# Performance work log

Hardware: AMD Instinct MI355X
Metric: run time of the kernel (lower is better)

## Reference

```python
import math
import jax, jax.numpy as jnp
from jax import lax
import numpy as np


D_MODEL = 1024
BATCH = 8
SEQ = 4096
DEPTH = 2

EXPAND = 2
D_INNER = EXPAND * D_MODEL
N_MEM = 256
EPS = 1e-6
NEG = -1e30
BIG = 1e30

POOL_WINDOWS = (2, 4, 8, 16)
POOL_WIDTH = 3 * D_INNER // 8
POOL_GROUP = POOL_WIDTH // len(POOL_WINDOWS)

RET_HEADS = 4
RET_DK = 128
RET_DV = 192
RET_CHUNK = 128
ROPE_BASE = 10000.0

MEM_HEADS = 4
MEM_DH = 128
MEM_WIDTH = MEM_HEADS * MEM_DH

NSA_HEADS = 12
NSA_KV = 2
NSA_HPG = NSA_HEADS // NSA_KV
NSA_DH = 128
CMP_BLOCK = 32
CMP_STRIDE = 16
CMP_HIDDEN = 256
SLC_BLOCK = 64
SLC_TOPK = 8
WINDOW = 512
NSA_QBLOCK = 32

REL_BUCKETS = 32
REL_MAX_DIST = 128

EVEN_SPLITS = (POOL_WIDTH, RET_HEADS * RET_DK, RET_HEADS * RET_DK, RET_HEADS * RET_DV, MEM_WIDTH, D_INNER)
ODD_SPLITS = (NSA_HEADS * NSA_DH,) + (NSA_KV * NSA_DH,) * 6 + (3 * NSA_HEADS, MEM_WIDTH, D_INNER)
EVEN_COLS = sum(EVEN_SPLITS)
ODD_COLS = sum(ODD_SPLITS)


def rmsnorm(x, g):
    xf = x.astype(jnp.float32)
    y = xf * lax.rsqrt(jnp.mean(xf * xf, axis=-1, keepdims=True) + EPS)
    return (y * g.astype(jnp.float32)).astype(x.dtype)


def split_cols(z, sizes):
    return jnp.split(z, np.cumsum(sizes)[:-1].tolist(), axis=-1)


def t5_bucket(rel):
    n = jnp.maximum(rel, 0)
    max_exact = REL_BUCKETS // 2
    nf = jnp.maximum(n, 1).astype(jnp.float32)
    large = max_exact + (jnp.log(nf / max_exact) / math.log(REL_MAX_DIST / max_exact)
                         * (REL_BUCKETS - max_exact)).astype(jnp.int32)
    large = jnp.minimum(large, REL_BUCKETS - 1)
    return jnp.where(n < max_exact, n, large)


def pool_mixer(u, w_grp, scale):
    B_, S, W = u.shape
    uf = u.astype(jnp.float32)
    cs = jnp.concatenate([jnp.zeros((B_, 1, W), jnp.float32), jnp.cumsum(uf, axis=1)], axis=1)
    t = jnp.arange(S)
    outs = []
    for gi, w in enumerate(POOL_WINDOWS):
        sl = slice(gi * POOL_GROUP, (gi + 1) * POOL_GROUP)
        lo = jnp.maximum(t + 1 - w, 0)
        cnt = (t + 1 - lo).astype(jnp.float32)[None, :, None]
        outs.append((cs[:, 1:, sl] - cs[:, lo, sl]) / cnt - uf[..., sl])
    pooled = jnp.stack(outs, axis=2)
    y = jnp.einsum('bsgc,gcd->bsgd', pooled, w_grp.astype(jnp.float32)).reshape(B_, S, W)
    return y * scale.astype(jnp.float32)


def rotary(x):
    S, Dh = x.shape[-2], x.shape[-1]
    half = Dh // 2
    inv = ROPE_BASE ** (-jnp.arange(half, dtype=jnp.float32) / half)
    ang = jnp.arange(S, dtype=jnp.float32)[:, None] * inv[None, :]
    cos, sin = jnp.cos(ang), jnp.sin(ang)
    x1 = x[..., :half].astype(jnp.float32)
    x2 = x[..., half:].astype(jnp.float32)
    return jnp.concatenate([x1 * cos - x2 * sin, x1 * sin + x2 * cos], axis=-1)


def retention(q, k, v):
    B_, S, _ = q.shape
    H, C = RET_HEADS, RET_CHUNK
    N = S // C
    qh = rotary(q.reshape(B_, S, H, RET_DK).transpose(0, 2, 1, 3)) * (RET_DK ** -0.5)
    kh = rotary(k.reshape(B_, S, H, RET_DK).transpose(0, 2, 1, 3))
    vh = v.reshape(B_, S, H, RET_DV).transpose(0, 2, 1, 3).astype(jnp.float32)
    log_g = jnp.log(1.0 - jnp.exp2(-5.0 - jnp.arange(H, dtype=jnp.float32)))
    n = jnp.arange(C, dtype=jnp.float32)
    diff = n[:, None] - n[None, :]
    decay_in = jnp.where(diff >= 0, jnp.exp(log_g[:, None, None] * jnp.maximum(diff, 0.0)), 0.0)
    xi = jnp.exp(log_g[:, None] * (n + 1.0))
    zeta = jnp.exp(log_g[:, None] * (C - 1.0 - n))
    g_chunk = jnp.exp(log_g * C)
    qc = qh.reshape(B_, H, N, C, RET_DK)
    kc = kh.reshape(B_, H, N, C, RET_DK)
    vc = vh.reshape(B_, H, N, C, RET_DV)
    att = jnp.einsum('bhncd,bhnmd->bhncm', qc, kc) * decay_in[None, :, None]
    o_inner = jnp.einsum('bhncm,bhnmv->bhncv', att, vc)
    kv = jnp.einsum('bhnmd,bhnmv->bhndv', kc * zeta[None, :, None, :, None], vc)

    def step(R, kv_n):
        return R * g_chunk[None, :, None, None] + kv_n, R

    _, R_prev = lax.scan(step, jnp.zeros((B_, H, RET_DK, RET_DV), jnp.float32), kv.transpose(2, 0, 1, 3, 4))
    R_prev = R_prev.transpose(1, 2, 0, 3, 4)
    o_cross = jnp.einsum('bhncd,bhndv->bhncv', qc * xi[None, :, None, :, None], R_prev)
    o = (o_inner + o_cross).reshape(B_, H, S, RET_DV)
    mu = jnp.mean(o, axis=-1, keepdims=True)
    var = jnp.mean((o - mu) ** 2, axis=-1, keepdims=True)
    o = (o - mu) * lax.rsqrt(var + EPS)
    return o.transpose(0, 2, 1, 3).reshape(B_, S, H * RET_DV)


def mem_attention(xq, mem_n, w_mem_kv):
    B_, S, _ = xq.shape
    M = mem_n.shape[1]
    mk, mv = jnp.split(mem_n @ w_mem_kv, 2, axis=-1)
    mk = mk.reshape(B_, M, MEM_HEADS, MEM_DH)
    mv = mv.reshape(B_, M, MEM_HEADS, MEM_DH)
    qh = xq.reshape(B_, S, MEM_HEADS, MEM_DH).astype(jnp.float32) * (MEM_DH ** -0.5)
    p = jax.nn.softmax(jnp.einsum('bshd,bmhd->bhsm', qh, mk), axis=-1)
    o = jnp.einsum('bhsm,bmhd->bshd', p, mv)
    return o.reshape(B_, S, MEM_WIDTH)


def compress(k, pe, w1, b1, w2):
    B_, S = k.shape[:2]
    n_cmp = (S - CMP_BLOCK) // CMP_STRIDE + 1
    idx = jnp.arange(n_cmp)[:, None] * CMP_STRIDE + jnp.arange(CMP_BLOCK)[None, :]
    blocks = k[:, idx] + pe[:, None, :]
    flat = blocks.transpose(0, 1, 3, 2, 4).reshape(B_, n_cmp, NSA_KV, CMP_BLOCK * NSA_DH)
    return jax.nn.silu(flat @ w1 + b1) @ w2


def cmp_to_slc_matrix(n_cmp, n_slc):
    cst = np.arange(n_cmp)[:, None] * CMP_STRIDE
    sst = np.arange(n_slc)[None, :] * SLC_BLOCK
    ov = np.clip(np.minimum(cst + CMP_BLOCK, sst + SLC_BLOCK) - np.maximum(cst, sst), 0, None)
    return jnp.asarray(ov / CMP_STRIDE, dtype=jnp.float32)


def nsa_attention(q, kc, vc, ks, vs, kw, vw, gate_logits, cmp_pe, cmp_w1, cmp_b1, cmp_w2, rel_bias):
    B_, S = q.shape[:2]
    QB = NSA_QBLOCK
    qh = q.reshape(B_, S, NSA_KV, NSA_HPG, NSA_DH).transpose(0, 2, 3, 1, 4).astype(jnp.float32) * (NSA_DH ** -0.5)

    def kv_heads(t):
        return t.reshape(B_, S, NSA_KV, NSA_DH)

    kcmp = compress(kv_heads(kc), cmp_pe[0], cmp_w1[0], cmp_b1[0], cmp_w2[0]).transpose(0, 2, 1, 3)
    vcmp = compress(kv_heads(vc), cmp_pe[1], cmp_w1[1], cmp_b1[1], cmp_w2[1]).transpose(0, 2, 1, 3)
    n_cmp = kcmp.shape[2]
    n_slc = S // SLC_BLOCK
    kslc = kv_heads(ks).reshape(B_, n_slc, SLC_BLOCK, NSA_KV, NSA_DH).transpose(0, 3, 1, 2, 4)
    vslc = kv_heads(vs).reshape(B_, n_slc, SLC_BLOCK, NSA_KV, NSA_DH).transpose(0, 3, 1, 2, 4)
    pad = ((0, 0), (0, 0), (WINDOW, 0), (0, 0))
    kwin = jnp.pad(kv_heads(kw).transpose(0, 2, 1, 3), pad)
    vwin = jnp.pad(kv_heads(vw).transpose(0, 2, 1, 3), pad)
    gates = jax.nn.sigmoid(gate_logits.astype(jnp.float32)).reshape(B_, S, 3, NSA_KV, NSA_HPG).transpose(0, 2, 3, 4, 1)
    overlap = cmp_to_slc_matrix(n_cmp, n_slc)
    cend = jnp.arange(n_cmp) * CMP_STRIDE + CMP_BLOCK - 1
    table = rel_bias.astype(jnp.float32)
    table_g = table.reshape(REL_BUCKETS, NSA_KV, NSA_HPG)
    k_sel = min(SLC_TOPK, n_slc)
    b_idx = jnp.arange(B_)[:, None, None, None]
    g_idx = jnp.arange(NSA_KV)[None, :, None, None]

    def head_bias(rel):
        return table[t5_bucket(rel)].transpose(2, 0, 1).reshape(NSA_KV, NSA_HPG, rel.shape[0], rel.shape[1])

    def masked_softmax(s, mask):
        return jax.nn.softmax(jnp.where(mask, s, NEG), axis=-1)

    def block(s0):
        tpos = s0 + jnp.arange(QB)
        qb = lax.dynamic_slice_in_dim(qh, s0, QB, axis=3)
        gb = lax.dynamic_slice_in_dim(gates, s0, QB, axis=4)
        rel_c = tpos[:, None] - cend[None, :]
        sc = jnp.einsum('bghqd,bgjd->bghqj', qb, kcmp) + head_bias(rel_c)
        pc = masked_softmax(sc, rel_c >= 0) * (tpos >= CMP_BLOCK - 1).astype(jnp.float32)[:, None]
        oc = jnp.einsum('bghqj,bgjd->bghqd', pc, vcmp)
        imp = jnp.einsum('bghqj,js->bgqs', pc, overlap)
        sblk = jnp.arange(n_slc)[None, :]
        cur = (tpos // SLC_BLOCK)[:, None]
        forced = (sblk == 0) | (sblk == cur) | (sblk == cur - 1)
        future = sblk * SLC_BLOCK > tpos[:, None]
        imp = jnp.where(forced, BIG, jnp.where(future, -BIG, imp))
        _, sel = lax.top_k(imp, k_sel)
        kg = kslc[b_idx, g_idx, sel].reshape(B_, NSA_KV, QB, k_sel * SLC_BLOCK, NSA_DH)
        vg = vslc[b_idx, g_idx, sel].reshape(B_, NSA_KV, QB, k_sel * SLC_BLOCK, NSA_DH)
        kpos_s = (sel[..., None] * SLC_BLOCK + jnp.arange(SLC_BLOCK)).reshape(B_, NSA_KV, QB, k_sel * SLC_BLOCK)
        rel_s = tpos[None, None, :, None] - kpos_s
        bias_s = table_g[t5_bucket(rel_s), g_idx].transpose(0, 1, 4, 2, 3)
        ss = jnp.einsum('bghqd,bgqkd->bghqk', qb, kg) + bias_s
        ps = masked_softmax(ss, (rel_s >= 0)[:, :, None])
        osel = jnp.einsum('bghqk,bgqkd->bghqd', ps, vg)
        kwb = lax.dynamic_slice_in_dim(kwin, s0, WINDOW + QB, axis=2)
        vwb = lax.dynamic_slice_in_dim(vwin, s0, WINDOW + QB, axis=2)
        kpos_w = s0 - WINDOW + jnp.arange(WINDOW + QB)
        rel_w = tpos[:, None] - kpos_w[None, :]
        mask_w = (rel_w >= 0) & (rel_w < WINDOW) & (kpos_w >= 0)[None, :]
        sw = jnp.einsum('bghqd,bgkd->bghqk', qb, kwb) + head_bias(rel_w)
        pw = masked_softmax(sw, mask_w)
        ow = jnp.einsum('bghqk,bgkd->bghqd', pw, vwb)
        return gb[:, 0, ..., None] * oc + gb[:, 1, ..., None] * osel + gb[:, 2, ..., None] * ow

    outs = lax.map(block, jnp.arange(S // QB) * QB)
    return outs.transpose(1, 0, 4, 2, 3, 5).reshape(B_, S, NSA_HEADS * NSA_DH)


def even_layer(h, mem_n, g, w_in, pool_w, pool_scale, w_mem_kv, w_out):
    u = rmsnorm(h, g)
    za, rq, rk, rv, xq, gate = split_cols(u @ w_in, EVEN_SPLITS)
    a = pool_mixer(za, pool_w, pool_scale)
    r = retention(rq, rk, rv)
    m = mem_attention(xq, mem_n, w_mem_kv)
    y = jnp.concatenate([a, r, m], axis=-1) * jax.nn.silu(gate.astype(jnp.float32))
    return h + (y @ w_out).astype(h.dtype)


def odd_layer(h, mem_n, g, w_in, cmp_pe, cmp_w1, cmp_b1, cmp_w2, w_mem_kv, w_out, rel_bias):
    u = rmsnorm(h, g)
    q, kc, vc, ks, vs, kw, vw, gl, xq, gate = split_cols(u @ w_in, ODD_SPLITS)
    c = nsa_attention(q, kc, vc, ks, vs, kw, vw, gl, cmp_pe, cmp_w1, cmp_b1, cmp_w2, rel_bias)
    m = mem_attention(xq, mem_n, w_mem_kv)
    y = jnp.concatenate([c, m], axis=-1) * jax.nn.silu(gate.astype(jnp.float32))
    return h + (y @ w_out).astype(h.dtype)


def setup_inputs(seed: int = 0) -> dict:
    key = jax.random.key(seed)
    ks = jax.random.split(key, 20)
    n_even = (DEPTH + 1) // 2
    n_odd = DEPTH // 2

    def nrm(k, shape, scale):
        return scale * jax.random.normal(k, shape, jnp.float32)

    return {
        'x': nrm(ks[0], (BATCH, SEQ, D_MODEL), 1.0),
        'mem': nrm(ks[1], (BATCH, N_MEM, D_MODEL), 1.0),
        'norm_g': 1.0 + nrm(ks[2], (DEPTH, D_MODEL), 0.05),
        'final_g': 1.0 + nrm(ks[3], (D_MODEL,), 0.05),
        'mem_norm_g': 1.0 + nrm(ks[4], (D_MODEL,), 0.05),
        'rel_bias': nrm(ks[5], (REL_BUCKETS, NSA_HEADS), 0.5),
        'ev_w_in': nrm(ks[6], (n_even, D_MODEL, EVEN_COLS), D_MODEL ** -0.5),
        'ev_pool_w': nrm(ks[7], (n_even, len(POOL_WINDOWS), POOL_GROUP, POOL_GROUP), POOL_GROUP ** -0.5),
        'ev_pool_scale': 1.0 + nrm(ks[8], (n_even, POOL_WIDTH), 0.1),
        'ev_w_mem_kv': nrm(ks[9], (n_even, D_MODEL, 2 * MEM_WIDTH), D_MODEL ** -0.5),
        'ev_w_out': nrm(ks[10], (n_even, D_INNER, D_MODEL), D_INNER ** -0.5),
        'od_w_in': nrm(ks[11], (n_odd, D_MODEL, ODD_COLS), D_MODEL ** -0.5),
        'od_cmp_pe': nrm(ks[12], (n_odd, 2, CMP_BLOCK, NSA_DH), 0.1),
        'od_cmp_w1': nrm(ks[13], (n_odd, 2, CMP_BLOCK * NSA_DH, CMP_HIDDEN), (CMP_BLOCK * NSA_DH) ** -0.5),
        'od_cmp_b1': nrm(ks[14], (n_odd, 2, CMP_HIDDEN), 0.01),
        'od_cmp_w2': nrm(ks[15], (n_odd, 2, CMP_HIDDEN, NSA_DH), CMP_HIDDEN ** -0.5),
        'od_w_mem_kv': nrm(ks[16], (n_odd, D_MODEL, 2 * MEM_WIDTH), D_MODEL ** -0.5),
        'od_w_out': nrm(ks[17], (n_odd, D_INNER, D_MODEL), D_INNER ** -0.5),
    }


def reference(x, mem, norm_g, final_g, mem_norm_g, rel_bias, ev_w_in, ev_pool_w, ev_pool_scale, ev_w_mem_kv, ev_w_out,
              od_w_in, od_cmp_pe, od_cmp_w1, od_cmp_b1, od_cmp_w2, od_w_mem_kv, od_w_out):
    mem_n = rmsnorm(mem, mem_norm_g)
    h = x
    for i in range(DEPTH):
        j = i // 2
        if i % 2 == 0:
            h = even_layer(h, mem_n, norm_g[i], ev_w_in[j], ev_pool_w[j], ev_pool_scale[j], ev_w_mem_kv[j], ev_w_out[j])
        else:
            h = odd_layer(h, mem_n, norm_g[i], od_w_in[j], od_cmp_pe[j], od_cmp_w1[j], od_cmp_b1[j], od_cmp_w2[j],
                          od_w_mem_kv[j], od_w_out[j], rel_bias)
    return rmsnorm(h, final_g)
```

## Files before the change

kernel.hip:

```cpp
#include <hip/hip_runtime.h>
#include <hip/hip_cooperative_groups.h>
#include <cstdio>
#include <cstdint>
namespace cg = cooperative_groups;

#define LAS __attribute__((address_space(3)))
#define GAS __attribute__((address_space(1)))
typedef unsigned short bf16_t;
typedef short bf16x8 __attribute__((ext_vector_type(8)));
typedef short s16x4 __attribute__((ext_vector_type(4)));
typedef float f32x4 __attribute__((ext_vector_type(4)));
typedef float f32x16 __attribute__((ext_vector_type(16)));
typedef unsigned u32x4 __attribute__((ext_vector_type(4)));
typedef unsigned u32x2 __attribute__((ext_vector_type(2)));

constexpr int BATCH = 8, SEQ = 4096, DM = 1024, MTOK = BATCH * SEQ, NMEM = 256, DIN = 2048;
constexpr float EPS = 1e-6f;
constexpr float LOG2E = 1.4426950408889634f;
constexpr int EV_LD = 5120, EV_ZA = 0, EV_RQ = 768, EV_RK = 1280, EV_RV = 1792, EV_XQ = 2560, EV_G = 3072;
constexpr int OD_LD = 5632, OD_N = 5888, OD_COLS = 5668, OD_Q = 0, OD_KC = 1536, OD_VC = 1792, OD_KS = 2048, OD_VS = 2304, OD_KW = 2560, OD_VW = 2816, OD_XQ = 3072, OD_G = 3584;
constexpr int GATE_LD = 40;
constexpr size_t MiB = 1u << 20;
constexpr size_t WS_CTL = 0, CTL_BYTES = 1 * MiB;
constexpr size_t WS_W0 = 1 * MiB;
constexpr size_t WS_W1 = WS_W0 + (size_t)EV_LD * DM * 2;
constexpr size_t WS_WO0 = WS_W1 + (size_t)OD_N * DM * 2;
constexpr size_t WS_WO1 = WS_WO0 + (size_t)DM * DIN * 2;
constexpr size_t WS_WM0 = WS_WO1 + (size_t)DM * DIN * 2;
constexpr size_t WS_WM1 = WS_WM0 + (size_t)DM * DM * 2;
constexpr size_t WS_WC1 = WS_WM1 + (size_t)DM * DM * 2;
constexpr size_t WS_WC2 = WS_WC1 + (size_t)2 * 256 * 4096 * 2;
constexpr size_t WS_WP = WS_WC2 + (size_t)2 * 128 * 256 * 2;
constexpr size_t WS_WEND = WS_WP + (size_t)4 * 192 * 192 * 2;
static_assert(WS_WEND <= 41 * MiB, "weights");
constexpr size_t WS_MEMN = 41 * MiB, WS_MKV0 = 45 * MiB, WS_MKV1 = 49 * MiB;
constexpr size_t WS_ROPE = 53 * MiB;
constexpr size_t WS_PART = 55 * MiB;
constexpr size_t WS_MISC = 57 * MiB;
constexpr size_t WS_Z = 58 * MiB;
constexpr size_t WS_R = 410 * MiB;
constexpr size_t WS_GATES = WS_R + 64 * MiB;
constexpr size_t WS_KCMP = WS_R + 70 * MiB, WS_VCMP = WS_R + 71 * MiB;
constexpr size_t WS_END = 506 * MiB;

constexpr int RING_BYTES = 131072, RSTD_OFF = RING_BYTES, RSTD_BYTES = 12 * 1024, MISC_OFF = RSTD_OFF + RSTD_BYTES, LDS_BYTES = 147456;

__device__ __forceinline__ unsigned f2bf(float f) { unsigned u = __builtin_bit_cast(unsigned, f); return (u + 0x7fffu + ((u >> 16) & 1u)) >> 16; }
__device__ __forceinline__ unsigned pk2(float lo, float hi) { return f2bf(lo) | (f2bf(hi) << 16); }
__device__ __forceinline__ float bf2f(unsigned short b) { return __builtin_bit_cast(float, (unsigned)b << 16); }
__device__ __forceinline__ unsigned cvt_pk_bf16(float lo, float hi) { unsigned r; asm volatile("v_cvt_pk_bf16_f32 %0, %1, %2" : "=v"(r) : "v"(lo), "v"(hi)); return r; }
__device__ __forceinline__ float wave_sum(float v) {
#pragma unroll
    for (int o = 1; o < 64; o <<= 1) v += __shfl_xor(v, o);
    return v;
}
__device__ __forceinline__ float fast_sigmoid(float v) { return __builtin_amdgcn_rcpf(1.f + __builtin_amdgcn_exp2f(-v * LOG2E)); }
#define LDS_WAIT() asm volatile("s_waitcnt lgkmcnt(0)" ::: "memory")
#define VM_WAIT() asm volatile("s_waitcnt vmcnt(0)" ::: "memory")

#define XB_TMO      128
#define XB_XCNT(j)  (256  + 64 * (j))
#define XB_XSUB(j)  (1280 + 64 * (j))
#define XB_XGEN(j)  (2304 + 64 * (j))
#define XB_TOP      3328
#define XB_TOPGEN   3392
#define XCD_BAR_WORDS 3456
#define XB_SPIN_CAP (1u << 18)
__device__ __forceinline__ unsigned xb_ld(unsigned* p)              { return __hip_atomic_load(p, __ATOMIC_RELAXED, __HIP_MEMORY_SCOPE_AGENT); }
__device__ __forceinline__ unsigned xb_add(unsigned* p, unsigned v) { return __hip_atomic_fetch_add(p, v, __ATOMIC_RELAXED, __HIP_MEMORY_SCOPE_AGENT); }
__device__ __forceinline__ unsigned xb_xcc_id() { return (unsigned)__builtin_amdgcn_s_getreg((3 << 11) | 20) & 0xFu; }
#define XB_SPIN(cond, bar) do { unsigned _sp = 0; while (cond) { __builtin_amdgcn_s_sleep(1); \
    if ((++_sp & 255u) == 0u) { if (xb_ld(&(bar)[XB_TMO])) break; if (_sp > XB_SPIN_CAP) { atomicAdd(&(bar)[XB_TMO], 1u); break; } } } } while (0)
struct XcdBarrier { unsigned* bar; unsigned x; volatile LAS unsigned* st; };
__device__ __forceinline__ XcdBarrier xcd_barrier_post(unsigned* bar, volatile LAS unsigned* st) {
    XcdBarrier b; b.bar = bar; b.x = xb_xcc_id(); b.st = st;
    if (threadIdx.x == 0) (void)xb_add(&bar[XB_XCNT(b.x)], 1u);
    return b;
}
__device__ __forceinline__ void xcd_barrier_complete(unsigned* bar, unsigned x, unsigned& nloc, unsigned& nx) {
    const unsigned G = gridDim.x * gridDim.y * gridDim.z;
    unsigned sum, cnt, mine, sp = 0u;
    for (;;) {
        sum = 0u; cnt = 0u; mine = 0u;
#pragma unroll
        for (unsigned j = 0; j < 16; ++j) { const unsigned c = xb_ld(&bar[XB_XCNT(j)]); sum += c; cnt += (c > 0u) ? 1u : 0u; mine = (j == x) ? c : mine; }
        if (sum == G) break;
        __builtin_amdgcn_s_sleep(1);
        if ((++sp & 255u) == 0u) { if (xb_ld(&bar[XB_TMO])) break; if (sp > XB_SPIN_CAP) { atomicAdd(&bar[XB_TMO], 1u); break; } }
    }
    nloc = mine > 0u ? mine : 1u; nx = cnt > 0u ? cnt : 1u;
}
__device__ __forceinline__ void xcd_barrier(const XcdBarrier& b) {
    asm volatile("s_waitcnt vmcnt(0)" ::: "memory");
    __syncthreads();
    if (threadIdx.x == 0) {
        unsigned* bar = b.bar;
        __builtin_amdgcn_s_waitcnt(0);
        unsigned nloc = b.st[0], nx = b.st[1];
        if (nloc == 0u) { xcd_barrier_complete(bar, b.x, nloc, nx); b.st[0] = nloc; b.st[1] = nx; }
        const unsigned old = xb_add(&bar[XB_XSUB(b.x)], 1u);
        const unsigned gen = old / nloc;
        if (old + 1u == (gen + 1u) * nloc) {
            __builtin_amdgcn_fence(__ATOMIC_RELEASE, "agent");
            asm volatile("s_waitcnt vmcnt(0)" ::: "memory");
            const unsigned og = xb_add(&bar[XB_TOP], 1u);
            const unsigned tg = og / nx;
            if (og + 1u == (tg + 1u) * nx) xb_add(&bar[XB_TOPGEN], 1u);
            else XB_SPIN(xb_ld(&bar[XB_TOPGEN]) == tg, bar);
            __builtin_amdgcn_fence(__ATOMIC_ACQUIRE, "agent");
            xb_add(&bar[XB_XGEN(b.x)], 1u);
            asm volatile("s_waitcnt vmcnt(0)" ::: "memory");
        } else {
            XB_SPIN(xb_ld(&bar[XB_XGEN(b.x)]) == gen, bar);
            __builtin_amdgcn_fence(__ATOMIC_ACQUIRE, "agent");
            asm volatile("s_waitcnt vmcnt(0)" ::: "memory");
        }
    }
    __syncthreads();
}

namespace pg8 {
constexpr int BM = 256, BK = 64, HALF = 128, HTB = HALF * BK * 2, STAGE_BYTES = 8 * HTB, NXCD = 8, WGM = 8;
__host__ __device__ __forceinline__ int lds_byte(int r, int c) { const int st = (r >> 4) * 2 + (c >> 5), rr = r & 15, cc = c & 31, ob = rr * 64 + cc * 2; return st * 1024 + (ob ^ (((ob >> 9) & 1) << 5)); }
__host__ __device__ __forceinline__ void stage_rc(int b, int& R, int& C) { const int st = b / 1024, sb = b % 1024, swz = sb ^ (((sb >> 9) & 1) << 5); R = (st >> 1) * 16 + swz / 64; C = (st & 1) * 32 + (swz % 64) / 2; }
__host__ __device__ __forceinline__ int perm32(int rho) { const int n = rho >> 4, i = rho & 15; return 8 * (i >> 2) + 4 * n + (i & 3); }
struct Unit { int pm, pn, idx; };
struct Gemm { const bf16_t* A; const bf16_t* Bt; int M, N, K, lda; };
struct StaticOrder {
    int nM, nN, nwg, G, c;
    __device__ void init(int M, int N, int G_, int c_) { nM = M / BM; nN = N / BM; nwg = nM * nN; G = G_; c = c_; }
    __device__ bool next(int i, Unit& u) const {
        const long L = (long)i * G + c; if (L >= nwg) return false;
        int wgid = (int)L; { const int q = nwg / NXCD, r = nwg % NXCD, xcd = wgid % NXCD, off = wgid / NXCD; wgid = (xcd < r ? xcd * (q + 1) : r * (q + 1) + (xcd - r) * q) + off; }
        const int nig = WGM * nN, gid = wgid / nig, fm = gid * WGM, gsz = (nM - fm) < WGM ? (nM - fm) : WGM;
        u.pm = fm + ((wgid % nig) % gsz); u.pn = (wgid % nig) / gsz; u.idx = i; return true;
    }
};
template <class Epi>
__device__ __forceinline__ void gemm_phase(LAS unsigned char* lds, const Gemm g, const StaticOrder& S, const Epi& E) {
    const int tid = threadIdx.x, wid = __builtin_amdgcn_readfirstlane(tid >> 6), lane = tid & 63, wr = wid >> 2, wc = wid & 3, fr = lane & 15, fq = lane >> 4;
    const int K = g.K, nt = K / BK, lda = g.lda;
    unsigned voffA[2], voffB[2];
#pragma unroll
    for (int i = 0; i < 2; ++i) { int R, C; stage_rc(tid * 16 + i * 8192, R, C); const int Rb = (R & ~31) + perm32(R & 31);
        voffA[i] = (unsigned)(R * lda + C) * 2u; voffB[i] = (unsigned)(Rb * K + C) * 2u; }
    const size_t kstep = (size_t)(BK * 2);
    const size_t hstepA = (size_t)HALF * lda * 2, hstepB = (size_t)HALF * K * 2;
    const size_t tstepA = 2 * hstepA, tstepB = 2 * hstepB;
    const unsigned ldsw = (unsigned)wid * 1024u;
    const int aoff = lds_byte(wr * 64 + fr, fq * 8), boff = lds_byte(wc * 32 + fr, fq * 8);
#define PG8_SA(b, h) (((b) * 2 + (h)) * HTB)
#define PG8_SB(b, h) ((4 + (b) * 2 + (h)) * HTB)
#define PG8_STAGE(bufoff, gbase, voff) do { _Pragma("unroll") for (int _i = 0; _i < 2; ++_i) \
        __builtin_amdgcn_global_load_lds((const unsigned*)((const char*)(gbase) + (voff)[_i]), (LAS unsigned*)(lds + (bufoff) + ldsw + _i * 8192), 16, 0, 0); } while (0)
#define PG8_LDA(dst, b, h) do { _Pragma("unroll") for (int m = 0; m < 4; ++m) _Pragma("unroll") for (int k = 0; k < 2; ++k) dst[m][k] = *(const LAS bf16x8*)(lds + PG8_SA(b, h) + aoff + m * 2048 + k * 1024); } while (0)
#define PG8_LDB(dst, b, h) do { _Pragma("unroll") for (int n = 0; n < 2; ++n) _Pragma("unroll") for (int k = 0; k < 2; ++k) dst[n][k] = *(const LAS bf16x8*)(lds + PG8_SB(b, h) + boff + n * 2048 + k * 1024); } while (0)
#define PG8_MMA(ai, bj, At, Bt) do { __builtin_amdgcn_s_setprio(1); _Pragma("unroll") for (int m = 0; m < 4; ++m) _Pragma("unroll") for (int n = 0; n < 2; ++n) _Pragma("unroll") for (int k = 0; k < 2; ++k) \
        acc[ai][bj][m][n] = __builtin_amdgcn_mfma_f32_16x16x32_bf16(Bt[n][k], At[m][k], acc[ai][bj][m][n], 0, 0, 0); __builtin_amdgcn_s_setprio(0); } while (0)
#define PG8_WAIT_V(n) asm volatile("s_waitcnt vmcnt(" #n ")" ::: "memory")
#define PG8_WAIT_L(n) asm volatile("s_waitcnt lgkmcnt(" #n ")" ::: "memory")
#define PG8_BAR __builtin_amdgcn_s_barrier()
#define PG8_SCHED __builtin_amdgcn_sched_barrier(0)
    Unit cur, nxt; int ui = 0;
    if (!S.next(0, cur)) return;
    f32x4 acc[2][2][4][2];
#pragma unroll
    for (int a = 0; a < 2; ++a)
#pragma unroll
        for (int b = 0; b < 2; ++b)
#pragma unroll
            for (int m = 0; m < 4; ++m)
#pragma unroll
                for (int n = 0; n < 2; ++n) acc[a][b][m][n] = (f32x4){0.f, 0.f, 0.f, 0.f};
    bf16x8 At[4][2], B0[2][2], B1[2][2];
    const char* cA = (const char*)g.A + (size_t)cur.pm * tstepA; const char* cB = (const char*)g.Bt + (size_t)cur.pn * tstepB;
    PG8_STAGE(PG8_SB(0, 0), cB, voffB); PG8_STAGE(PG8_SB(0, 1), cB + hstepB, voffB); PG8_STAGE(PG8_SA(0, 0), cA, voffA); PG8_STAGE(PG8_SA(0, 1), cA + hstepA, voffA);
    if (wr == 1) PG8_BAR;
    PG8_WAIT_V(2); PG8_BAR;
    PG8_STAGE(PG8_SB(1, 0), cB + kstep, voffB); PG8_STAGE(PG8_SA(1, 0), cA + kstep, voffA); PG8_STAGE(PG8_SB(1, 1), cB + hstepB + kstep, voffB);
    PG8_WAIT_V(6); PG8_BAR;
    for (;;) {
        const bool has_next = S.next(ui + 1, nxt);
        const char* nA = has_next ? (const char*)g.A + (size_t)nxt.pm * tstepA : cA; const char* nB = has_next ? (const char*)g.Bt + (size_t)nxt.pn * tstepB : cB;
        for (int t = 0; t < nt; t += 2) {
            const bool last = (t == nt - 2);
            const char* a1 = cA + (size_t)(t + 1) * kstep;
            const char* a2 = last ? nA : cA + (size_t)(t + 2) * kstep; const char* b2 = last ? nB : cB + (size_t)(t + 2) * kstep;
            const char* a3 = a2 + kstep; const char* b3 = b2 + kstep;
            PG8_LDB(B0, 0, 0); PG8_LDB(B1, 0, 1); PG8_SCHED; PG8_LDA(At, 0, 0); PG8_STAGE(PG8_SA(1, 1), a1 + hstepA, voffA);
            PG8_WAIT_V(8); PG8_WAIT_L(0); PG8_BAR; PG8_MMA(0, 0, At, B0); PG8_MMA(0, 1, At, B1); PG8_BAR; PG8_SCHED;
            PG8_LDA(At, 0, 1); PG8_STAGE(PG8_SB(0, 0), b2, voffB); PG8_STAGE(PG8_SB(0, 1), b2 + hstepB, voffB); PG8_STAGE(PG8_SA(0, 0), a2, voffA);
            PG8_WAIT_V(8); PG8_WAIT_L(0); PG8_BAR; PG8_MMA(1, 0, At, B0); PG8_MMA(1, 1, At, B1); PG8_BAR; PG8_SCHED;
            PG8_LDB(B0, 1, 0); PG8_LDB(B1, 1, 1); PG8_SCHED; PG8_LDA(At, 1, 0); PG8_STAGE(PG8_SA(0, 1), a2 + hstepA, voffA);
            PG8_WAIT_V(8); PG8_WAIT_L(0); PG8_BAR; PG8_MMA(0, 0, At, B0); PG8_MMA(0, 1, At, B1); PG8_BAR; PG8_SCHED;
            PG8_LDA(At, 1, 1); PG8_STAGE(PG8_SB(1, 0), b3, voffB); PG8_STAGE(PG8_SB(1, 1), b3 + hstepB, voffB); PG8_STAGE(PG8_SA(1, 0), a3, voffA);
            PG8_WAIT_V(8); PG8_WAIT_L(0); PG8_BAR; PG8_MMA(1, 0, At, B0); PG8_MMA(1, 1, At, B1); PG8_BAR; PG8_SCHED;
        }
        if (wr == 0) PG8_BAR;
        E(acc, cur, wr, wc, fr, fq);
        if (!has_next) break;
#pragma unroll
        for (int a = 0; a < 2; ++a)
#pragma unroll
            for (int b = 0; b < 2; ++b)
#pragma unroll
                for (int m = 0; m < 4; ++m)
#pragma unroll
                    for (int n = 0; n < 2; ++n) acc[a][b][m][n] = (f32x4){0.f, 0.f, 0.f, 0.f};
        cur = nxt; cA = nA; cB = nB; ++ui;
        if (wr == 1) PG8_BAR;
    }
    PG8_WAIT_V(0);
    PG8_BAR;
#undef PG8_SA
#undef PG8_SB
#undef PG8_STAGE
#undef PG8_LDA
#undef PG8_LDB
#undef PG8_MMA
#undef PG8_WAIT_V
#undef PG8_WAIT_L
#undef PG8_BAR
#undef PG8_SCHED
}
}

struct EpiIn {
    bf16_t* Z; int ldz; const LAS float* rstd; int pn_silu, pn_gate; float* gates; int zlo, zhi;
    __device__ __forceinline__ void operator()(const f32x4 (&acc)[2][2][4][2], const pg8::Unit& u, int wr, int wc, int fr, int fq) const {
        const int rl0 = wr * 64 + fr, col0 = u.pn * 256 + wc * 32 + 8 * fq;
        const bool is_gate = (u.pn == pn_gate), is_silu = (u.pn >= pn_silu) && !is_gate;
#pragma unroll
        for (int ai = 0; ai < 2; ++ai)
#pragma unroll
            for (int m = 0; m < 4; ++m) {
                const int rl = rl0 + ai * 128 + m * 16; const float rs = rstd[u.idx * 256 + rl]; const size_t row = (size_t)u.pm * 256 + rl;
#pragma unroll
                for (int bj = 0; bj < 2; ++bj) {
                    f32x4 v0 = acc[ai][bj][m][0] * rs, v1 = acc[ai][bj][m][1] * rs;
                    if (is_gate) {
                        const int c = wc * 32 + 8 * fq + bj * 128;
                        if (c < 36) { float* gp = gates + row * GATE_LD + c;
#pragma unroll
                            for (int j = 0; j < 4; ++j) { gp[j] = fast_sigmoid(v0[j]); if (c + 4 + j < 36) gp[4 + j] = fast_sigmoid(v1[j]); } }
                    } else {
                        if (is_silu) {
#pragma unroll
                            for (int j = 0; j < 4; ++j) { v0[j] = v0[j] * fast_sigmoid(v0[j]); v1[j] = v1[j] * fast_sigmoid(v1[j]); }
                            if (u.pn >= zlo && u.pn < zhi) { v0 = (f32x4){0.f, 0.f, 0.f, 0.f}; v1 = v0; }
                        }
                        u32x4 w; w.x = cvt_pk_bf16(v0[0], v0[1]); w.y = cvt_pk_bf16(v0[2], v0[3]); w.z = cvt_pk_bf16(v1[0], v1[1]); w.w = cvt_pk_bf16(v1[2], v1[3]);
                        *(u32x4*)(Z + row * ldz + col0 + bj * 128) = w;
                    }
                }
            }
    }
};
struct EpiBf {
    bf16_t* O; int ldc;
    __device__ __forceinline__ void operator()(const f32x4 (&acc)[2][2][4][2], const pg8::Unit& u, int wr, int wc, int fr, int fq) const {
        const int row0 = u.pm * 256 + wr * 64 + fr, col0 = u.pn * 256 + wc * 32 + 8 * fq;
#pragma unroll
        for (int ai = 0; ai < 2; ++ai)
#pragma unroll
            for (int m = 0; m < 4; ++m)
#pragma unroll
                for (int bj = 0; bj < 2; ++bj) {
                    const f32x4 v0 = acc[ai][bj][m][0], v1 = acc[ai][bj][m][1];
                    u32x4 w; w.x = cvt_pk_bf16(v0[0], v0[1]); w.y = cvt_pk_bf16(v0[2], v0[3]); w.z = cvt_pk_bf16(v1[0], v1[1]); w.w = cvt_pk_bf16(v1[2], v1[3]);
                    *(u32x4*)(O + (size_t)(row0 + ai * 128 + m * 16) * ldc + col0 + bj * 128) = w;
                }
    }
};
struct EpiOut {
    const float* base; float* out; bf16_t* hb; float* part;
    __device__ __forceinline__ void operator()(const f32x4 (&acc)[2][2][4][2], const pg8::Unit& u, int wr, int wc, int fr, int fq) const {
        const int row0 = u.pm * 256 + wr * 64 + fr, col0 = u.pn * 256 + wc * 32 + 8 * fq;
#pragma unroll
        for (int ai = 0; ai < 2; ++ai)
#pragma unroll
            for (int m = 0; m < 4; ++m) {
                const size_t row = (size_t)(row0 + ai * 128 + m * 16); float ss = 0.f;
#pragma unroll
                for (int bj = 0; bj < 2; ++bj) {
                    const size_t off = row * DM + col0 + bj * 128;
                    const f32x4 b0 = *(const f32x4*)(base + off), b1 = *(const f32x4*)(base + off + 4);
                    const f32x4 v0 = acc[ai][bj][m][0] + b0, v1 = acc[ai][bj][m][1] + b1;
                    *(f32x4*)(out + off) = v0; *(f32x4*)(out + off + 4) = v1;
                    u32x4 w; w.x = cvt_pk_bf16(v0[0], v0[1]); w.y = cvt_pk_bf16(v0[2], v0[3]); w.z = cvt_pk_bf16(v1[0], v1[1]); w.w = cvt_pk_bf16(v1[2], v1[3]);
                    *(u32x4*)(hb + off) = w;
                    ss += (v0[0] * v0[0] + v0[1] * v0[1]) + (v0[2] * v0[2] + v0[3] * v0[3]) + (v1[0] * v1[0] + v1[1] * v1[1]) + (v1[2] * v1[2] + v1[3] * v1[3]);
                }
                ss += __shfl_xor(ss, 16); ss += __shfl_xor(ss, 32);
                if (fq == 0) part[row * 16 + u.pn * 4 + wc] = ss;
            }
    }
};

struct Args { const float* in[18]; float* out; unsigned char* ws; int ph_lo, ph_hi; };
struct Frame {
    LAS unsigned char* lds; int tid, lane, wave, G, bid;
    unsigned char* ws;
};
#define KSWZ(row, colB) ((row) * 256 + ((colB) ^ (((row) & 7) << 4)))
#define SBAR() __builtin_amdgcn_sched_barrier(0)
__device__ __forceinline__ int crow(int r, int hi) { return (r & 3) + 8 * (r >> 2) + 4 * hi; }
template <int NCB> __device__ __forceinline__ int v_st(int k, int c) { const int kk = (k & ~0xC) | ((k & 4) << 1) | ((k & 8) >> 1); return ((kk >> 3) * NCB + (c >> 5)) * 512 + ((kk & 7) * 32 + (c & 31)) * 2; }
__device__ __forceinline__ int v_rd_base(int lane) { return ((lane & 3) << 3) | (((lane >> 2) & 3) << 6) | (((lane >> 4) & 1) << 5) | (((lane >> 5) & 1) << 8); }
template <int OFF> __device__ __forceinline__ s16x4 tr_read(int vb) { s16x4 r; asm volatile("ds_read_b64_tr_b16 %0, %1 offset:%2" : "=&v"(r) : "v"(vb), "i"(OFF) : "memory"); return r; }
__device__ __forceinline__ int lds_addr(const LAS void* p) { return (int)(unsigned)(size_t)p; }
__device__ __forceinline__ void qkt(f32x16& p0, f32x16& p1, const LAS char* Ks, const bf16x8* qr, int r32, int hi) {
    p0 = f32x16{}; p1 = f32x16{};
#pragma unroll
    for (int d0 = 0; d0 < 8; ++d0) { const int cb = (d0 * 16 + hi * 8) * 2;
        const bf16x8 b0 = *(const LAS bf16x8*)(Ks + KSWZ(r32, cb));
        const bf16x8 b1 = *(const LAS bf16x8*)(Ks + KSWZ(32 + r32, cb));
        p0 = __builtin_amdgcn_mfma_f32_32x32x16_bf16(b0, qr[d0], p0, 0, 0, 0);
        p1 = __builtin_amdgcn_mfma_f32_32x32x16_bf16(b1, qr[d0], p1, 0, 0, 0); }
}
__device__ __forceinline__ void pack_p(const f32x16& p0, const f32x16& p1, bf16x8& pa0, bf16x8& pa1, bf16x8& pa2, bf16x8& pa3) {
#define PK4(P, BASE, OUT) do { unsigned a0 = cvt_pk_bf16(P[BASE + 0], P[BASE + 1]), a1 = cvt_pk_bf16(P[BASE + 2], P[BASE + 3]);   \
    unsigned b0 = cvt_pk_bf16(P[BASE + 4], P[BASE + 5]), b1 = cvt_pk_bf16(P[BASE + 6], P[BASE + 7]);                              \
    auto r0 = __builtin_amdgcn_permlane32_swap(a0, b0, false, false); auto r1 = __builtin_amdgcn_permlane32_swap(a1, b1, false, false); \
    u32x4 w = {r0[0], r1[0], r0[1], r1[1]}; OUT = __builtin_bit_cast(bf16x8, w); } while (0)
    PK4(p0, 0, pa0); PK4(p0, 8, pa1); PK4(p1, 0, pa2); PK4(p1, 8, pa3);
#undef PK4
}
__device__ __forceinline__ float xhalf_max(float v) { auto rr = __builtin_amdgcn_permlane32_swap(__float_as_uint(v), __float_as_uint(v), false, false); return fmaxf(__uint_as_float(rr[0]), __uint_as_float(rr[1])); }
__device__ __forceinline__ float xhalf_sum(float v) { auto rr = __builtin_amdgcn_permlane32_swap(__float_as_uint(v), __float_as_uint(v), false, false); return __uint_as_float(rr[0]) + __uint_as_float(rr[1]); }
template <int ND> __device__ __forceinline__ void softmax_step(f32x16& p0, f32x16& p1, float& m, float& l, f32x16 (&o)[ND]) {
    float pmax = p0[0];
#pragma unroll
    for (int r = 1; r < 16; ++r) pmax = fmaxf(pmax, p0[r]);
#pragma unroll
    for (int r = 0; r < 16; ++r) pmax = fmaxf(pmax, p1[r]);
    pmax = xhalf_max(pmax);
    const float mn = fmaxf(m, pmax);
    const float alpha = __builtin_amdgcn_exp2f(m - mn);
    m = mn;
    float ps = 0.f;
#pragma unroll
    for (int r = 0; r < 16; ++r) { p0[r] = __builtin_amdgcn_exp2f(p0[r] - mn); ps += p0[r]; }
#pragma unroll
    for (int r = 0; r < 16; ++r) { p1[r] = __builtin_amdgcn_exp2f(p1[r] - mn); ps += p1[r]; }
    ps = xhalf_sum(ps);
    l = l * alpha + ps;
    if (__any(alpha != 1.f)) {
#pragma unroll
        for (int d = 0; d < ND; ++d)
#pragma unroll
            for (int r = 0; r < 16; ++r) o[d][r] *= alpha;
    }
}
template <int NCB, int D0> __device__ __forceinline__ void pv_one(f32x16& od, int vb, bf16x8 pa0, bf16x8 pa1, bf16x8 pa2, bf16x8 pa3) {
    constexpr int KS = NCB * 1024, HF = NCB * 512, B0 = D0 * 512;
    const s16x4 l0 = tr_read<B0>(vb), h0 = tr_read<B0 + HF>(vb), l1 = tr_read<B0 + KS>(vb), h1 = tr_read<B0 + KS + HF>(vb);
    const s16x4 l2 = tr_read<B0 + 2 * KS>(vb), h2 = tr_read<B0 + 2 * KS + HF>(vb), l3 = tr_read<B0 + 3 * KS>(vb), h3 = tr_read<B0 + 3 * KS + HF>(vb);
    asm volatile("s_waitcnt lgkmcnt(0)" ::: "memory"); SBAR();
#define PKV(L, H) (bf16x8){L[0], L[1], L[2], L[3], H[0], H[1], H[2], H[3]}
    od = __builtin_amdgcn_mfma_f32_32x32x16_bf16(PKV(l0, h0), pa0, od, 0, 0, 0);
    od = __builtin_amdgcn_mfma_f32_32x32x16_bf16(PKV(l1, h1), pa1, od, 0, 0, 0);
    od = __builtin_amdgcn_mfma_f32_32x32x16_bf16(PKV(l2, h2), pa2, od, 0, 0, 0);
    od = __builtin_amdgcn_mfma_f32_32x32x16_bf16(PKV(l3, h3), pa3, od, 0, 0, 0);
#undef PKV
}
template <int NCB> __device__ __forceinline__ void pv_all(f32x16 (&o)[NCB], int vb, bf16x8 pa0, bf16x8 pa1, bf16x8 pa2, bf16x8 pa3) {
    pv_one<NCB, 0>(o[0], vb, pa0, pa1, pa2, pa3); pv_one<NCB, 1>(o[1], vb, pa0, pa1, pa2, pa3); pv_one<NCB, 2>(o[2], vb, pa0, pa1, pa2, pa3); pv_one<NCB, 3>(o[3], vb, pa0, pa1, pa2, pa3);
    if constexpr (NCB == 6) { pv_one<NCB, 4>(o[4], vb, pa0, pa1, pa2, pa3); pv_one<NCB, 5>(o[5], vb, pa0, pa1, pa2, pa3); }
}
struct KReg { bf16x8 a, b; };
template <int NCB> struct VReg { bf16x8 v[NCB == 4 ? 2 : 3]; };
__device__ __forceinline__ void k_load(KReg& s, const bf16_t* kp, size_t ld, int tid) { const int sr = tid >> 4, sc = (tid & 15) * 8;
    s.a = *(const bf16x8*)(kp + (size_t)sr * ld + sc); s.b = *(const bf16x8*)(kp + (size_t)(32 + sr) * ld + sc); }
__device__ __forceinline__ void k_write(LAS char* Kl, const KReg& s, int tid) { const int sr = tid >> 4, kc = (tid & 15) * 16;
    *(LAS bf16x8*)(Kl + KSWZ(sr, kc)) = s.a; *(LAS bf16x8*)(Kl + KSWZ(32 + sr, kc)) = s.b; }
template <int NCB> __device__ __forceinline__ void v_load(VReg<NCB>& s, const bf16_t* vp, size_t ld, int tid) {
    if constexpr (NCB == 4) { const int sr = tid >> 4, sc = (tid & 15) * 8; s.v[0] = *(const bf16x8*)(vp + (size_t)sr * ld + sc); s.v[1] = *(const bf16x8*)(vp + (size_t)(32 + sr) * ld + sc); }
    else {
#pragma unroll
        for (int i = 0; i < 3; ++i) { const int id = tid + 512 * i, row = id / 24, c = (id % 24) * 8; s.v[i] = *(const bf16x8*)(vp + (size_t)row * ld + c); } }
}
template <int NCB> __device__ __forceinline__ void v_write(LAS char* Vl, const VReg<NCB>& s, int tid) {
    if constexpr (NCB == 4) { const int sr = tid >> 4, sc = (tid & 15) * 8; *(LAS bf16x8*)(Vl + v_st<4>(sr, sc)) = s.v[0]; *(LAS bf16x8*)(Vl + v_st<4>(32 + sr, sc)) = s.v[1]; }
    else {
#pragma unroll
        for (int i = 0; i < 3; ++i) { const int id = tid + 512 * i, row = id / 24, c = (id % 24) * 8; *(LAS bf16x8*)(Vl + v_st<6>(row, c)) = s.v[i]; } }
}
__device__ __forceinline__ void q_load(bf16x8 (&qr)[8], const bf16_t* qrow  , int hi) {
#pragma unroll
    for (int d0 = 0; d0 < 8; ++d0) qr[d0] = *(const bf16x8*)(qrow + d0 * 16 + hi * 8);
}
template <int ND> __device__ __forceinline__ void store_y(bf16_t* yrow, const f32x16 (&o)[ND], float sc, int hi) {
#pragma unroll
    for (int d0 = 0; d0 < ND; ++d0)
#pragma unroll
        for (int rg = 0; rg < 4; ++rg) { u32x2* p = (u32x2*)(yrow + 32 * d0 + 8 * rg + 4 * hi); const u32x2 g = *p;
            const float g0 = __builtin_bit_cast(float, g.x << 16), g1 = __builtin_bit_cast(float, g.x & 0xffff0000u), g2 = __builtin_bit_cast(float, g.y << 16), g3 = __builtin_bit_cast(float, g.y & 0xffff0000u);
            u32x2 w; w.x = cvt_pk_bf16(o[d0][4 * rg] * sc * g0, o[d0][4 * rg + 1] * sc * g1); w.y = cvt_pk_bf16(o[d0][4 * rg + 2] * sc * g2, o[d0][4 * rg + 3] * sc * g3); *p = w; }
}

__device__ __forceinline__ void mem_attn_phase(const Frame& F, bf16_t* Z, int ldz, int xq_col, int y_col, const bf16_t* mkv, int unit_lo, int unit_step) {
    const int tid = F.tid, lane = F.lane, r32 = lane & 31, hi = lane >> 5, wave = F.wave;
    LAS char* Kl = (LAS char*)F.lds; LAS char* Vl = Kl + 32768;
    constexpr float C = 0.08838834764831845f * LOG2E;
    for (int u = unit_lo; u < BATCH * 4 * 16; u += unit_step) {
        const int b = u >> 6, head = (u >> 4) & 3, tb = u & 15;
        const size_t t = (size_t)b * SEQ + tb * 256 + wave * 32 + r32;
        bf16x8 qr[8]; q_load(qr, Z + t * ldz + xq_col + head * 128, hi);
        const bf16_t* kp = mkv + (size_t)b * NMEM * DM + head * 128; const bf16_t* vp = kp + 512;
        float m = -1e30f, l = 0.f; f32x16 o[4] = {};
        KReg ks; VReg<4> vs;
        k_load(ks, kp, DM, tid); v_load<4>(vs, vp, DM, tid); k_write(Kl, ks, tid); v_write<4>(Vl, vs, tid); __syncthreads();
        for (int j = 0; j < 4; ++j) {
            const int bo = (j & 1) * 16384;
            if (j + 1 < 4) { k_load(ks, kp + (size_t)(j + 1) * 64 * DM, DM, tid); v_load<4>(vs, vp + (size_t)(j + 1) * 64 * DM, DM, tid); }
            f32x16 p0, p1; qkt(p0, p1, Kl + bo, qr, r32, hi);
#pragma unroll
            for (int r = 0; r < 16; ++r) { p0[r] *= C; p1[r] *= C; }
            softmax_step<4>(p0, p1, m, l, o);
            bf16x8 pa0, pa1, pa2, pa3; pack_p(p0, p1, pa0, pa1, pa2, pa3);
            pv_all<4>(o, lds_addr(Vl + bo) + v_rd_base(lane), pa0, pa1, pa2, pa3);
            if (j + 1 < 4) { k_write(Kl + (bo ^ 16384), ks, tid); v_write<4>(Vl + (bo ^ 16384), vs, tid); }
            __syncthreads();
        }
        store_y<4>(Z + t * ldz + y_col + head * 128, o, 1.f / l, hi);
    }
}

__device__ __forceinline__ void pool_phase(const Frame& F, bf16_t* Z, const bf16_t* WP, const float* scale, int unit_lo, int unit_step) {
    const int tid = F.tid, lane = F.lane, r32 = lane & 31, hi = lane >> 5, wave = F.wave;
    LAS char* Wl = (LAS char*)F.lds;
    for (int u = unit_lo; u < BATCH * 16 * 4; u += unit_step) {
        const int g = u & 3, tb = (u >> 2) & 15, b = u >> 6;
        const int win = 2 << g;
        { const bf16_t* wsrc = WP + (size_t)g * 192 * 192;
#pragma unroll
          for (int i = 0; i < 9; ++i) { const int id = tid + 512 * i, row = id / 24, c = id % 24; *(LAS bf16x8*)(Wl + row * 400 + c * 16) = *(const bf16x8*)(wsrc + row * 192 + c * 8); } }
        __syncthreads();
        const int tloc = tb * 256 + wave * 32 + r32;
        const bf16_t* zrow = Z + ((size_t)b * SEQ + tloc) * EV_LD + EV_ZA + g * 192;
        const int cnt = (tloc + 1 < win) ? tloc + 1 : win; const float icnt = 1.0f / (float)cnt;
        f32x16 o[6] = {};
#pragma unroll 1
        for (int s = 0; s < 12; ++s) {
            const bf16_t* p = zrow + 16 * s + 8 * hi;
            float accv[8]; float cur[8];
            { const bf16x8 v = *(const bf16x8*)p;
#pragma unroll
              for (int j = 0; j < 8; ++j) { cur[j] = bf2f((unsigned short)v[j]); accv[j] = cur[j]; } }
            for (int i = 1; i < cnt; ++i) { const bf16x8 v = *(const bf16x8*)(p - (size_t)i * EV_LD);
#pragma unroll
              for (int j = 0; j < 8; ++j) accv[j] += bf2f((unsigned short)v[j]); }
            u32x4 w; w.x = cvt_pk_bf16(accv[0] * icnt - cur[0], accv[1] * icnt - cur[1]); w.y = cvt_pk_bf16(accv[2] * icnt - cur[2], accv[3] * icnt - cur[3]);
            w.z = cvt_pk_bf16(accv[4] * icnt - cur[4], accv[5] * icnt - cur[5]); w.w = cvt_pk_bf16(accv[6] * icnt - cur[6], accv[7] * icnt - cur[7]);
            const bf16x8 bfrag = __builtin_bit_cast(bf16x8, w);
#pragma unroll
            for (int ob = 0; ob < 6; ++ob) { const bf16x8 afrag = *(const LAS bf16x8*)(Wl + (32 * ob + r32) * 400 + (16 * s + 8 * hi) * 2);
                o[ob] = __builtin_amdgcn_mfma_f32_32x32x16_bf16(afrag, bfrag, o[ob], 0, 0, 0); }
        }
        bf16_t* yrow = Z + ((size_t)b * SEQ + tloc) * EV_LD + EV_G + g * 192; const float* sc = scale + g * 192;
#pragma unroll
        for (int ob = 0; ob < 6; ++ob)
#pragma unroll
            for (int rg = 0; rg < 4; ++rg) { const int c = 32 * ob + 8 * rg + 4 * hi; const f32x4 s4 = *(const f32x4*)(sc + c); u32x2* p = (u32x2*)(yrow + c); const u32x2 gg = *p;
                const float g0 = __builtin_bit_cast(float, gg.x << 16), g1 = __builtin_bit_cast(float, gg.x & 0xffff0000u), g2 = __builtin_bit_cast(float, gg.y << 16), g3 = __builtin_bit_cast(float, gg.y & 0xffff0000u);
                u32x2 w; w.x = cvt_pk_bf16(o[ob][4 * rg] * s4.x * g0, o[ob][4 * rg + 1] * s4.y * g1); w.y = cvt_pk_bf16(o[ob][4 * rg + 2] * s4.z * g2, o[ob][4 * rg + 3] * s4.w * g3); *p = w; }
        __syncthreads();
    }
}


constexpr int RET_KV_ELEMS = 192 * 128;
__device__ __forceinline__ float ret_log2_gamma(int h) { return log2f(1.0f - exp2f(-5.0f - (float)h)); }
__device__ __forceinline__ void ret_a_phase(const Frame& F, bf16_t* Z, const float* ropec, const float* ropes, float* kvT, int unit_lo, int unit_step) {
    const int tid = F.tid, lane = F.lane, wave = F.wave;
    LAS char* Kimg = (LAS char*)F.lds; LAS char* Vimg = Kimg + 32768;
    for (int u = unit_lo; u < BATCH * 4 * 32; u += unit_step) {
        const int b = u >> 7, h = (u >> 5) & 3, n = u & 31, c0 = n * 128;
        const float lgam = ret_log2_gamma(h);
#pragma unroll
        for (int i = 0; i < 2; ++i) {
            const int id = tid + 512 * i, m = id >> 3, c = id & 7, pos = c0 + m;
            bf16_t* row = Z + ((size_t)b * SEQ + pos) * EV_LD;
            const f32x4 ca = *(const f32x4*)(ropec + pos * 64 + 8 * c), cb = *(const f32x4*)(ropec + pos * 64 + 8 * c + 4);
            const f32x4 sa = *(const f32x4*)(ropes + pos * 64 + 8 * c), sb = *(const f32x4*)(ropes + pos * 64 + 8 * c + 4);
            float cs[8] = {ca.x, ca.y, ca.z, ca.w, cb.x, cb.y, cb.z, cb.w}, sn[8] = {sa.x, sa.y, sa.z, sa.w, sb.x, sb.y, sb.z, sb.w};
            const float zeta = exp2f((float)(127 - m) * lgam);
            { bf16_t* kp = row + EV_RK + h * 128 + 8 * c; const bf16x8 x1 = *(const bf16x8*)kp, x2 = *(const bf16x8*)(kp + 64);
              float o1[8], o2[8];
#pragma unroll
              for (int j = 0; j < 8; ++j) { const float a = bf2f((unsigned short)x1[j]), bb = bf2f((unsigned short)x2[j]); o1[j] = a * cs[j] - bb * sn[j]; o2[j] = a * sn[j] + bb * cs[j]; }
              u32x4 w1 = {cvt_pk_bf16(o1[0], o1[1]), cvt_pk_bf16(o1[2], o1[3]), cvt_pk_bf16(o1[4], o1[5]), cvt_pk_bf16(o1[6], o1[7])};
              u32x4 w2 = {cvt_pk_bf16(o2[0], o2[1]), cvt_pk_bf16(o2[2], o2[3]), cvt_pk_bf16(o2[4], o2[5]), cvt_pk_bf16(o2[6], o2[7])};
              *(u32x4*)kp = w1; *(u32x4*)(kp + 64) = w2;
              u32x4 z1 = {cvt_pk_bf16(o1[0] * zeta, o1[1] * zeta), cvt_pk_bf16(o1[2] * zeta, o1[3] * zeta), cvt_pk_bf16(o1[4] * zeta, o1[5] * zeta), cvt_pk_bf16(o1[6] * zeta, o1[7] * zeta)};
              u32x4 z2 = {cvt_pk_bf16(o2[0] * zeta, o2[1] * zeta), cvt_pk_bf16(o2[2] * zeta, o2[3] * zeta), cvt_pk_bf16(o2[4] * zeta, o2[5] * zeta), cvt_pk_bf16(o2[6] * zeta, o2[7] * zeta)};
              LAS char* img = Kimg + (m >> 6) * 16384;
              *(LAS u32x4*)(img + v_st<4>(m & 63, 8 * c)) = z1; *(LAS u32x4*)(img + v_st<4>(m & 63, 64 + 8 * c)) = z2; }
            { bf16_t* qp = row + EV_RQ + h * 128 + 8 * c; const bf16x8 x1 = *(const bf16x8*)qp, x2 = *(const bf16x8*)(qp + 64);
              float o1[8], o2[8];
#pragma unroll
              for (int j = 0; j < 8; ++j) { const float a = bf2f((unsigned short)x1[j]), bb = bf2f((unsigned short)x2[j]); o1[j] = (a * cs[j] - bb * sn[j]) * 0.08838834764831845f; o2[j] = (a * sn[j] + bb * cs[j]) * 0.08838834764831845f; }
              u32x4 w1 = {cvt_pk_bf16(o1[0], o1[1]), cvt_pk_bf16(o1[2], o1[3]), cvt_pk_bf16(o1[4], o1[5]), cvt_pk_bf16(o1[6], o1[7])};
              u32x4 w2 = {cvt_pk_bf16(o2[0], o2[1]), cvt_pk_bf16(o2[2], o2[3]), cvt_pk_bf16(o2[4], o2[5]), cvt_pk_bf16(o2[6], o2[7])};
              *(u32x4*)qp = w1; *(u32x4*)(qp + 64) = w2; }
        }
#pragma unroll
        for (int i = 0; i < 6; ++i) { const int id = tid + 512 * i, m = id / 24, c = id % 24;
            const bf16x8 v = *(const bf16x8*)(Z + ((size_t)b * SEQ + c0 + m) * EV_LD + EV_RV + h * 192 + 8 * c);
            *(LAS bf16x8*)(Vimg + (m >> 6) * 24576 + v_st<6>(m & 63, 8 * c)) = v; }
        __syncthreads();
        const int kbk = wave & 3, dvb0 = (wave >> 2) * 3;
        const int vbK = lds_addr(Kimg) + v_rd_base(lane) + kbk * 512, vbV = lds_addr(Vimg) + v_rd_base(lane) + dvb0 * 512;
        f32x16 acc[3] = {};
#pragma unroll
        for (int T = 0; T < 2; ++T)
#pragma unroll
            for (int ks = 0; ks < 4; ++ks) {
                const s16x4 bl = tr_read<0>(vbK + T * 16384 + ks * 4096), bh = tr_read<0>(vbK + T * 16384 + ks * 4096 + 2048);
                s16x4 al[3], ah[3];
#pragma unroll
                for (int i = 0; i < 3; ++i) { al[i] = tr_read<0>(vbV + T * 24576 + ks * 6144 + i * 512); ah[i] = tr_read<0>(vbV + T * 24576 + ks * 6144 + 3072 + i * 512); }
                asm volatile("s_waitcnt lgkmcnt(0)" ::: "memory"); SBAR();
                const bf16x8 bf = (bf16x8){bl[0], bl[1], bl[2], bl[3], bh[0], bh[1], bh[2], bh[3]};
#pragma unroll
                for (int i = 0; i < 3; ++i) { const bf16x8 af = (bf16x8){al[i][0], al[i][1], al[i][2], al[i][3], ah[i][0], ah[i][1], ah[i][2], ah[i][3]};
                    acc[i] = __builtin_amdgcn_mfma_f32_32x32x16_bf16(af, bf, acc[i], 0, 0, 0); }
            }
        float* dst = kvT + (size_t)u * RET_KV_ELEMS;
        const int r32 = lane & 31, hi = lane >> 5;
#pragma unroll
        for (int i = 0; i < 3; ++i)
#pragma unroll
            for (int r = 0; r < 16; ++r) dst[(size_t)(32 * (dvb0 + i) + crow(r, hi)) * 128 + 32 * kbk + r32] = acc[i][r];
        __syncthreads();
    }
}
__device__ __forceinline__ void ret_scan_phase(const Frame& F, float* kvT) {
    for (int idx = F.bid * 512 + F.tid; idx < 32 * (RET_KV_ELEMS / 4); idx += F.G * 512) {
        const int bh = idx / (RET_KV_ELEMS / 4), e = idx % (RET_KV_ELEMS / 4), h = bh & 3;
        const float gch = exp2f(128.0f * ret_log2_gamma(h));
        f32x4* p = (f32x4*)(kvT + (size_t)bh * 32 * RET_KV_ELEMS) + e;
        f32x4 R = {0.f, 0.f, 0.f, 0.f};
#pragma unroll 4
        for (int n = 0; n < 32; ++n) { const f32x4 t = p[(size_t)n * (RET_KV_ELEMS / 4)]; p[(size_t)n * (RET_KV_ELEMS / 4)] = R; R = R * gch + t; }
    }
}
__device__ __forceinline__ void ret_c_phase(const Frame& F, bf16_t* Z, const float* kvT, int unit_lo, int unit_step) {
    const int tid = F.tid, lane = F.lane, wave = F.wave, r32 = lane & 31, hi = lane >> 5;
    LAS char* Kl = (LAS char*)F.lds; LAS char* Vl = Kl + 32768; LAS float* st = (LAS float*)(Kl + 32768 + 49152);
    for (int u = unit_lo; u < BATCH * 4 * 32; u += unit_step) {
        const int b = u >> 7, h = (u >> 5) & 3, n = u & 31, c0 = n * 128;
        const float lgam = ret_log2_gamma(h);
        const bf16_t* zb = Z + ((size_t)b * SEQ + c0) * EV_LD;
        { KReg k0, k1; VReg<6> v0, v1;
          k_load(k0, zb + EV_RK + h * 128, EV_LD, tid); k_load(k1, zb + (size_t)64 * EV_LD + EV_RK + h * 128, EV_LD, tid);
          v_load<6>(v0, zb + EV_RV + h * 192, EV_LD, tid); v_load<6>(v1, zb + (size_t)64 * EV_LD + EV_RV + h * 192, EV_LD, tid);
          k_write(Kl, k0, tid); k_write(Kl + 16384, k1, tid); v_write<6>(Vl, v0, tid); v_write<6>(Vl + 24576, v1, tid); }
        const int q4 = wave & 3, dvb0 = (wave >> 2) * 3, ti = 32 * q4 + r32;
        bf16x8 qr[8]; q_load(qr, zb + (size_t)ti * EV_LD + EV_RQ + h * 128, hi);
        __syncthreads();
        f32x16 o[3] = {};
        const int ntile = (q4 >> 1) + 1;
        for (int j = 0; j < ntile; ++j) {
            f32x16 p0, p1; qkt(p0, p1, Kl + j * 16384, qr, r32, hi);
#pragma unroll
            for (int r = 0; r < 16; ++r) { const int d0 = ti - (64 * j + crow(r, hi)), d1 = d0 - 32;
                p0[r] = d0 >= 0 ? p0[r] * exp2f((float)d0 * lgam) : 0.f; p1[r] = d1 >= 0 ? p1[r] * exp2f((float)d1 * lgam) : 0.f; }
            bf16x8 pa0, pa1, pa2, pa3; pack_p(p0, p1, pa0, pa1, pa2, pa3);
            const int vb = lds_addr(Vl + j * 24576) + v_rd_base(lane) + dvb0 * 512;
            pv_one<6, 0>(o[0], vb, pa0, pa1, pa2, pa3); pv_one<6, 0>(o[1], vb + 512, pa0, pa1, pa2, pa3); pv_one<6, 0>(o[2], vb + 1024, pa0, pa1, pa2, pa3);
        }
        { const float xi = exp2f((float)(ti + 1) * lgam);
#pragma unroll
          for (int s = 0; s < 8; ++s) { u32x4 w = __builtin_bit_cast(u32x4, qr[s]);
              w.x = cvt_pk_bf16(__builtin_bit_cast(float, w.x << 16) * xi, __builtin_bit_cast(float, w.x & 0xffff0000u) * xi); w.y = cvt_pk_bf16(__builtin_bit_cast(float, w.y << 16) * xi, __builtin_bit_cast(float, w.y & 0xffff0000u) * xi);
              w.z = cvt_pk_bf16(__builtin_bit_cast(float, w.z << 16) * xi, __builtin_bit_cast(float, w.z & 0xffff0000u) * xi); w.w = cvt_pk_bf16(__builtin_bit_cast(float, w.w << 16) * xi, __builtin_bit_cast(float, w.w & 0xffff0000u) * xi);
              qr[s] = __builtin_bit_cast(bf16x8, w); }
          const float* rp = kvT + (size_t)u * RET_KV_ELEMS;
#pragma unroll
          for (int i = 0; i < 3; ++i)
#pragma unroll
              for (int s = 0; s < 8; ++s) { const float* a = rp + (size_t)(32 * (dvb0 + i) + r32) * 128 + 16 * s + 8 * hi; const f32x4 a0 = *(const f32x4*)a, a1 = *(const f32x4*)(a + 4);
                  u32x4 w = {cvt_pk_bf16(a0.x, a0.y), cvt_pk_bf16(a0.z, a0.w), cvt_pk_bf16(a1.x, a1.y), cvt_pk_bf16(a1.z, a1.w)};
                  o[i] = __builtin_amdgcn_mfma_f32_32x32x16_bf16(__builtin_bit_cast(bf16x8, w), qr[s], o[i], 0, 0, 0); } }
        float s1 = 0.f, s2 = 0.f;
#pragma unroll
        for (int i = 0; i < 3; ++i)
#pragma unroll
            for (int r = 0; r < 16; ++r) { s1 += o[i][r]; s2 += o[i][r] * o[i][r]; }
        s1 = xhalf_sum(s1); s2 = xhalf_sum(s2);
        if (hi == 0) { st[(wave * 32 + r32) * 2] = s1; st[(wave * 32 + r32) * 2 + 1] = s2; }
        __syncthreads();
        const float t1 = s1 + st[((wave ^ 4) * 32 + r32) * 2], t2 = s2 + st[((wave ^ 4) * 32 + r32) * 2 + 1];
        const float mu = t1 * (1.f / 192.f), var = fmaxf(t2 * (1.f / 192.f) - mu * mu, 0.f), rs = 1.0f / sqrtf(var + EPS);
#pragma unroll
        for (int i = 0; i < 3; ++i)
#pragma unroll
            for (int r = 0; r < 16; ++r) o[i][r] = (o[i][r] - mu) * rs;
        store_y<3>(Z + ((size_t)b * SEQ + c0 + ti) * EV_LD + EV_G + 768 + h * 192 + 32 * dvb0, o, 1.f, hi);
        __syncthreads();
    }
}

__device__ __forceinline__ void compress_phase(const Frame& F, const bf16_t* Z, const bf16_t* W1t, const bf16_t* W2t, const float* b1, const float* b1part, bf16_t* kcmp, bf16_t* vcmp, int unit_lo, int unit_step) {
    const int tid = F.tid, lane = F.lane, wave = F.wave, r32 = lane & 31, hi = lane >> 5;
    LAS char* Al = (LAS char*)F.lds; LAS char* Hs = Al + 32768;
    for (int u = unit_lo; u < 128; u += unit_step) {
        const int kv = u >> 6, rt = u & 63;
        const bf16_t* w1 = W1t + (size_t)kv * 256 * 4096; const bf16_t* w2 = W2t + (size_t)kv * 128 * 256;
        bf16_t* dstc = kv ? vcmp : kcmp; const int zc = kv ? OD_VC : OD_KC;
        if (rt == 0 && tid < 256) { const int bg = tid >> 4, c = tid & 15; *(u32x4*)(dstc + ((size_t)bg * 256 + 255) * 128 + c * 8) = (u32x4){0u, 0u, 0u, 0u}; }
        const int sr = tid >> 4, sc = (tid & 15) * 8;
        const bf16_t* rp[2];
#pragma unroll
        for (int i = 0; i < 2; ++i) { int r = rt * 64 + sr + 32 * i; if (r > 4079) r = 4079; const int g = r & 1, bj = r >> 1, b = bj / 255, j = bj % 255;
            rp[i] = Z + ((size_t)b * SEQ + 16 * j) * OD_LD + zc + g * 128 + sc; }
        KReg a; a.a = *(const bf16x8*)rp[0]; a.b = *(const bf16x8*)rp[1];
        k_write(Al, a, tid);
        const bf16_t* wrow = w1 + (size_t)(32 * wave + r32) * 4096 + 8 * hi;
        bf16x8 bcur[8], bnxt[8];
#pragma unroll
        for (int s = 0; s < 8; ++s) bcur[s] = *(const bf16x8*)(wrow + 16 * s);
        f32x16 acc[2] = {};
        __syncthreads();
#pragma unroll 1
        for (int l = 0; l < 32; ++l) {
            const int bo = (l & 1) * 16384;
            if (l + 1 < 32) { a.a = *(const bf16x8*)(rp[0] + (size_t)(l + 1) * OD_LD); a.b = *(const bf16x8*)(rp[1] + (size_t)(l + 1) * OD_LD);
#pragma unroll
                for (int s = 0; s < 8; ++s) bnxt[s] = *(const bf16x8*)(wrow + (l + 1) * 128 + 16 * s); }
#pragma unroll
            for (int s = 0; s < 8; ++s) { const int cb = (16 * s + 8 * hi) * 2;
                const bf16x8 a0 = *(const LAS bf16x8*)(Al + bo + KSWZ(r32, cb)), a1 = *(const LAS bf16x8*)(Al + bo + KSWZ(32 + r32, cb));
                acc[0] = __builtin_amdgcn_mfma_f32_32x32x16_bf16(a0, bcur[s], acc[0], 0, 0, 0);
                acc[1] = __builtin_amdgcn_mfma_f32_32x32x16_bf16(a1, bcur[s], acc[1], 0, 0, 0); }
            if (l + 1 < 32) { k_write(Al + (bo ^ 16384), a, tid);
#pragma unroll
                for (int s = 0; s < 8; ++s) bcur[s] = bnxt[s]; }
            __syncthreads();
        }
        { const int col = 32 * wave + r32; float bb = b1[kv * 256 + col];
          for (int j = 0; j < 32; ++j) bb += b1part[(kv * 32 + j) * 256 + col];
#pragma unroll
          for (int rb = 0; rb < 2; ++rb)
#pragma unroll
              for (int r = 0; r < 16; ++r) { const float v = acc[rb][r] + bb; const float sv = v * fast_sigmoid(v);
                  *(LAS unsigned short*)(Hs + (32 * rb + crow(r, hi)) * 528 + col * 2) = (unsigned short)f2bf(sv); } }
        __syncthreads();
        { const int rb = wave & 1, cbk = wave >> 1; f32x16 o2 = {};
#pragma unroll
          for (int s = 0; s < 16; ++s) { const bf16x8 af = *(const LAS bf16x8*)(Hs + (32 * rb + r32) * 528 + (16 * s + 8 * hi) * 2);
              const bf16x8 bf = *(const bf16x8*)(w2 + (size_t)(32 * cbk + r32) * 256 + 16 * s + 8 * hi);
              o2 = __builtin_amdgcn_mfma_f32_32x32x16_bf16(af, bf, o2, 0, 0, 0); }
#pragma unroll
          for (int r = 0; r < 16; ++r) { const int row = rt * 64 + 32 * rb + crow(r, hi);
              if (row < 4080) { const int g = row & 1, bj = row >> 1, b = bj / 255, j = bj % 255;
                  dstc[(((size_t)b * 2 + g) * 256 + j) * 128 + 32 * cbk + r32] = (bf16_t)f2bf(o2[r]); } } }
        __syncthreads();
    }
}

__device__ __forceinline__ void nsa_post(f32x16& p0, f32x16& p1, int t, int kbase, int kstride, int limit, bool sel, int kvalid, const LAS float* tbl, int hi, bool fast) {
    constexpr float C = 0.08838834764831845f * LOG2E;
    const float NEGINF = -__builtin_inff();
    if (fast) { const float b128 = tbl[128];
#pragma unroll
        for (int r = 0; r < 16; ++r) { p0[r] = sel ? p0[r] * C + b128 : NEGINF; p1[r] = sel ? p1[r] * C + b128 : NEGINF; }
        return; }
#pragma unroll
    for (int r = 0; r < 16; ++r) {
        { const int k = crow(r, hi); const int rel = t - (kbase + kstride * k); const bool ok = sel && rel >= 0 && rel < limit && k < kvalid; const int idx = rel < 0 ? 0 : (rel > 128 ? 128 : rel);
          p0[r] = ok ? p0[r] * C + tbl[idx] : NEGINF; }
        { const int k = 32 + crow(r, hi); const int rel = t - (kbase + kstride * k); const bool ok = sel && rel >= 0 && rel < limit && k < kvalid; const int idx = rel < 0 ? 0 : (rel > 128 ? 128 : rel);
          p1[r] = ok ? p1[r] * C + tbl[idx] : NEGINF; }
    }
}
constexpr int NSA_FIN_OFF = 32768, NSA_IMP_OFF = 32768, NSA_SEL_OFF = 131072, NSA_TB_OFF = NSA_SEL_OFF + 256;
static_assert(NSA_TB_OFF + 6 * 132 * 4 <= RSTD_OFF + RSTD_BYTES, "nsa lds");
struct LdRegs { bf16x8 k[8], v[8]; };
__device__ __forceinline__ void ld_load(LdRegs& r, const bf16_t* kp, size_t ldk, const bf16_t* vp, size_t ldv, int lt, bool with_v) {
    asm volatile("" : "+v"(lt));
#pragma unroll
    for (int i = 0; i < 8; ++i) { const int c = lt + 128 * i, row = c >> 4, cc = (c & 15) * 8; r.k[i] = *(const bf16x8*)(kp + (size_t)row * ldk + cc); }
    if (with_v) {
#pragma unroll
        for (int i = 0; i < 8; ++i) { const int c = lt + 128 * i, row = c >> 4, cc = (c & 15) * 8; r.v[i] = *(const bf16x8*)(vp + (size_t)row * ldv + cc); } }
}
__device__ __forceinline__ void ld_write(LAS char* Kl, LAS char* Vl, const LdRegs& r, int lt, bool with_v) {
    asm volatile("" : "+v"(lt));
#pragma unroll
    for (int i = 0; i < 8; ++i) { const int c = lt + 128 * i, row = c >> 4, cc = (c & 15); *(LAS bf16x8*)(Kl + KSWZ(row, cc * 16)) = r.k[i]; }
    if (with_v) {
#pragma unroll
        for (int i = 0; i < 8; ++i) { const int c = lt + 128 * i, row = c >> 4, cc = (c & 15); *(LAS bf16x8*)(Vl + v_st<4>(row, cc * 8)) = r.v[i]; } }
}
__device__ __forceinline__ void nsa_phase(const Frame& F, bf16_t* Z, const float* gates, const bf16_t* kcmp, const bf16_t* vcmp, const float* tbias) {
    const int tid = F.tid, lane = F.lane, wave = F.wave, r32 = lane & 31, hi = lane >> 5, lt = tid - 384;
    LAS char* Kl = (LAS char*)F.lds; LAS char* Vl = Kl + 16384;
    LAS float* imp = (LAS float*)(Kl + NSA_IMP_OFF); LAS unsigned long long* selm = (LAS unsigned long long*)(Kl + NSA_SEL_OFF); LAS float* tb = (LAS float*)(Kl + NSA_TB_OFF);
    const bool cw = wave < 6;
    LAS float* finw = (LAS float*)(Kl + NSA_FIN_OFF) + wave * 4096 + lane;
    const int vb = lds_addr(Vl) + v_rd_base(lane);
    for (int round = 0; round < 8; ++round) {
        const int rank = round * 256 + ((round & 1) ? (255 - F.bid) : F.bid);
        if (F.bid >= 256) break;
        const int qt = 127 - (rank >> 4), bg = rank & 15, b = bg >> 1, g = bg & 1, s0 = qt * 32, t = s0 + r32;
        const int head = cw ? wave : 0, hg = g * 6 + head;
        const bf16_t* zb = Z + (size_t)b * SEQ * OD_LD;
        const bf16_t* kc = kcmp + (size_t)bg * 256 * 128; const bf16_t* vc = vcmp + (size_t)bg * 256 * 128;
        const int jmax = (s0 >> 4) > 254 ? 254 : (s0 >> 4), ntc = (jmax >> 6) + 1, cur = s0 >> 6;
        for (int i = tid; i < 6 * 32 * 65; i += 512) imp[i] = 0.f;
        for (int i = tid; i < 6 * 132; i += 512) tb[i] = tbias[g * 6 * 132 + i];
        const LAS float* tbl = tb + head * 132;
        const float* gp = gates + ((size_t)b * SEQ + t) * GATE_LD + hg;
        bf16x8 qr[8]; f32x16 o[4] = {};
        if (cw) {
            q_load(qr, zb + (size_t)t * OD_LD + OD_Q + hg * 128, hi);
            float m = -1e30f, l = 0.f;
            for (int j = 0; j < ntc; ++j) {
                __syncthreads();
                { f32x16 p0, p1; qkt(p0, p1, Kl, qr, r32, hi);
                  nsa_post(p0, p1, t, 16 * 64 * j + 31, 16, 1 << 30, true, 255 - 64 * j, tbl, hi, false);
                  float pmax = p0[0];
#pragma unroll
                  for (int r = 1; r < 16; ++r) pmax = fmaxf(pmax, p0[r]);
#pragma unroll
                  for (int r = 0; r < 16; ++r) pmax = fmaxf(pmax, p1[r]);
                  pmax = xhalf_max(pmax); const float mn = fmaxf(m, pmax); float ps = 0.f;
#pragma unroll
                  for (int r = 0; r < 16; ++r) ps += __builtin_amdgcn_exp2f(p0[r] - mn) + __builtin_amdgcn_exp2f(p1[r] - mn);
                  ps = xhalf_sum(ps); l = l * __builtin_amdgcn_exp2f(m - mn) + ps; m = mn; }
                __syncthreads(); }
            const float inv_l = (l > 0.f && t >= 31) ? 1.0f / l : 0.f;
            for (int j = 0; j < ntc; ++j) {
                __syncthreads();
                { f32x16 p0, p1; qkt(p0, p1, Kl, qr, r32, hi);
                  nsa_post(p0, p1, t, 16 * 64 * j + 31, 16, 1 << 30, true, 255 - 64 * j, tbl, hi, false);
#pragma unroll
                  for (int r = 0; r < 16; ++r) { p0[r] = __builtin_amdgcn_exp2f(p0[r] - m) * inv_l; p1[r] = __builtin_amdgcn_exp2f(p1[r] - m) * inv_l; }
                  LAS float* ip = imp + (head * 32 + r32) * 65 + 16 * j + hi;
#pragma unroll
                  for (int gq = 0; gq < 4; ++gq) {
                      { const float own = 2.f * (p0[4 * gq] + p0[4 * gq + 1] + p0[4 * gq + 2]) + p0[4 * gq + 3]; const int J = 2 * gq;
                        __hip_atomic_fetch_add(ip + J, own, __ATOMIC_RELAXED, __HIP_MEMORY_SCOPE_WORKGROUP); __hip_atomic_fetch_add(ip + J + 1, p0[4 * gq + 3], __ATOMIC_RELAXED, __HIP_MEMORY_SCOPE_WORKGROUP); }
                      { const float own = 2.f * (p1[4 * gq] + p1[4 * gq + 1] + p1[4 * gq + 2]) + p1[4 * gq + 3]; const int J = 8 + 2 * gq;
                        __hip_atomic_fetch_add(ip + J, own, __ATOMIC_RELAXED, __HIP_MEMORY_SCOPE_WORKGROUP); __hip_atomic_fetch_add(ip + J + 1, p1[4 * gq + 3], __ATOMIC_RELAXED, __HIP_MEMORY_SCOPE_WORKGROUP); }
                  }
                  bf16x8 pa0, pa1, pa2, pa3; pack_p(p0, p1, pa0, pa1, pa2, pa3);
                  pv_all<4>(o, vb, pa0, pa1, pa2, pa3); }
                __syncthreads(); }
        } else {
            LdRegs lr;
            ld_load(lr, kc, 128, vc, 128, lt, false);
            for (int j = 0; j < ntc; ++j) { ld_write(Kl, Vl, lr, lt, false); __syncthreads();
                if (j + 1 < ntc) ld_load(lr, kc + (size_t)(j + 1) * 64 * 128, 128, vc, 128, lt, false);
                __syncthreads(); }
            ld_load(lr, kc, 128, vc, 128, lt, true);
            for (int j = 0; j < ntc; ++j) { ld_write(Kl, Vl, lr, lt, true); __syncthreads();
                if (j + 1 < ntc) ld_load(lr, kc + (size_t)(j + 1) * 64 * 128, 128, vc + (size_t)(j + 1) * 64 * 128, 128, lt, true);
                __syncthreads(); }
        }
        for (int i = 0; i < 4; ++i) { const int tt = wave * 4 + i, tq = s0 + tt;
            float v = 0.f;
#pragma unroll
            for (int h = 0; h < 6; ++h) v += imp[(h * 32 + tt) * 65 + lane];
            const bool forced = (lane == 0) || (lane == cur) || (lane == cur - 1), future = lane * 64 > tq;
            v = forced ? 1e30f : (future ? -1e30f : v);
            unsigned long long msk = 0ull;
            for (int k = 0; k < 8; ++k) { float bv = v; int bi = lane;
#pragma unroll
                for (int off = 1; off < 64; off <<= 1) { const float ov = __shfl_xor(bv, off); const int oi = __shfl_xor(bi, off); if (ov > bv || (ov == bv && oi < bi)) { bv = ov; bi = oi; } }
                msk |= 1ull << bi; if (lane == bi) v = -__builtin_inff(); }
            msk &= (2ull << cur) - 1ull;
            if (lane == 0) selm[tt] = msk; }
        __syncthreads();
        const unsigned long long mymask = selm[r32]; unsigned long long uni;
        { unsigned lo = (unsigned)mymask, hi32 = (unsigned)(mymask >> 32);
#pragma unroll
          for (int off = 1; off < 32; off <<= 1) { lo |= __shfl_xor(lo, off); hi32 |= __shfl_xor(hi32, off); }
          uni = ((unsigned long long)(unsigned)__builtin_amdgcn_readfirstlane(hi32) << 32) | (unsigned)__builtin_amdgcn_readfirstlane(lo); }
        const int jt0 = (s0 - 511) < 0 ? 0 : (s0 - 511) >> 6, ntw = cur - jt0 + 1;
        if (cw) {
            { const float g_cmp = gp[0];
#pragma unroll
              for (int d = 0; d < 4; ++d)
#pragma unroll
                  for (int r = 0; r < 16; ++r) finw[(d * 16 + r) * 64] = g_cmp * o[d][r]; }
            { float ms = -1e30f, ls = 0.f;
#pragma unroll
              for (int d = 0; d < 4; ++d) o[d] = f32x16{};
              unsigned long long rem = uni;
              while (rem != 0ull) { const int J = __builtin_ctzll(rem); rem &= rem - 1;
                  __syncthreads();
                  const bool sel = (mymask >> J) & 1ull;
                  if (__any(sel)) { f32x16 p0, p1; qkt(p0, p1, Kl, qr, r32, hi);
                      nsa_post(p0, p1, t, 64 * J, 1, 1 << 30, sel, 64, tbl, hi, s0 - (64 * J + 63) >= 128);
                      softmax_step<4>(p0, p1, ms, ls, o);
                      bf16x8 pa0, pa1, pa2, pa3; pack_p(p0, p1, pa0, pa1, pa2, pa3);
                      pv_all<4>(o, vb, pa0, pa1, pa2, pa3); }
                  __syncthreads(); }
              const float sc = gp[12] / ls;
#pragma unroll
              for (int d = 0; d < 4; ++d)
#pragma unroll
                  for (int r = 0; r < 16; ++r) finw[(d * 16 + r) * 64] += sc * o[d][r]; }
            { float mw = -1e30f, lw = 0.f;
#pragma unroll
              for (int d = 0; d < 4; ++d) o[d] = f32x16{};
              for (int j = 0; j < ntw; ++j) { const int kb0 = (jt0 + j) * 64;
                  __syncthreads();
                  { f32x16 p0, p1; qkt(p0, p1, Kl, qr, r32, hi);
                    nsa_post(p0, p1, t, kb0, 1, 512, true, 64, tbl, hi, (s0 - (kb0 + 63) >= 128) && (s0 + 31 - kb0 < 512));
                    softmax_step<4>(p0, p1, mw, lw, o);
                    bf16x8 pa0, pa1, pa2, pa3; pack_p(p0, p1, pa0, pa1, pa2, pa3);
                    pv_all<4>(o, vb, pa0, pa1, pa2, pa3); }
                  __syncthreads(); }
              const float sc = gp[24] / lw;
#pragma unroll
              for (int d = 0; d < 4; ++d)
#pragma unroll
                  for (int r = 0; r < 16; ++r) o[d][r] = finw[(d * 16 + r) * 64] + sc * o[d][r];
              store_y<4>(Z + ((size_t)b * SEQ + t) * OD_LD + OD_G + hg * 128, o, 1.f, hi); }
        } else {
            LdRegs lr;
            { unsigned long long rem = uni; int J = __builtin_ctzll(rem); rem &= rem - 1;
              ld_load(lr, zb + (size_t)J * 64 * OD_LD + OD_KS + g * 128, OD_LD, zb + (size_t)J * 64 * OD_LD + OD_VS + g * 128, OD_LD, lt, true);
              for (;;) { ld_write(Kl, Vl, lr, lt, true); __syncthreads();
                  const bool more = rem != 0ull;
                  if (more) { J = __builtin_ctzll(rem); rem &= rem - 1;
                      ld_load(lr, zb + (size_t)J * 64 * OD_LD + OD_KS + g * 128, OD_LD, zb + (size_t)J * 64 * OD_LD + OD_VS + g * 128, OD_LD, lt, true); }
                  __syncthreads();
                  if (!more) break; } }
            ld_load(lr, zb + (size_t)jt0 * 64 * OD_LD + OD_KW + g * 128, OD_LD, zb + (size_t)jt0 * 64 * OD_LD + OD_VW + g * 128, OD_LD, lt, true);
            for (int j = 0; j < ntw; ++j) { const int kb0 = (jt0 + j) * 64;
                ld_write(Kl, Vl, lr, lt, true); __syncthreads();
                if (j + 1 < ntw) ld_load(lr, zb + (size_t)(kb0 + 64) * OD_LD + OD_KW + g * 128, OD_LD, zb + (size_t)(kb0 + 64) * OD_LD + OD_VW + g * 128, OD_LD, lt, true);
                __syncthreads(); }
        }
        __syncthreads();
    }
}

template <int MAP>
__device__ __forceinline__ void transpose_item(const float* W, int K, int N, bf16_t* WT, const float* kscale, LAS float* scr, int item, int lane) {
    const int nblk = (N + 31) / 32, kb = item / nblk, nb = item % nblk, k0 = 64 * kb, n0 = 32 * nb;
    const int nl = n0 + (lane & 31);
#pragma unroll 8
    for (int i = 0; i < 32; ++i) { const int kk = 2 * i + (lane >> 5); float v = 0.f; if (nl < N) v = W[(size_t)(k0 + kk) * N + nl]; if (kscale) v *= kscale[k0 + kk]; scr[kk * 33 + (lane & 31)] = v; }
    LDS_WAIT(); asm volatile("" ::: "memory");
    const int c = lane & 7;
#pragma unroll
    for (int j = 0; j < 4; ++j) { const int n = (lane >> 3) + 8 * j; const LAS float* s = scr + (8 * c) * 33 + n;
        u32x4 o; o.x = pk2(s[0 * 33], s[1 * 33]); o.y = pk2(s[2 * 33], s[3 * 33]); o.z = pk2(s[4 * 33], s[5 * 33]); o.w = pk2(s[6 * 33], s[7 * 33]);
        const int ncol = n0 + n;
        if (ncol < N) {
            int drow = ncol;
            if (MAP == 1) { if (ncol >= 3620) drow = OD_G + (ncol - 3620); else if (ncol >= 3108) drow = OD_XQ + (ncol - 3108); else if (ncol >= 3072) drow = OD_LD + (ncol - 3072); }
            *(u32x4*)(WT + (size_t)drow * K + k0 + 8 * c) = o; } }
    LDS_WAIT(); asm volatile("" ::: "memory");
}
__device__ __forceinline__ int t5_bucket(int n) {
    if (n < 16) return n;
    int l = 16 + (int)(__logf((float)n * (1.f / 16.f)) / 2.0794415416798357f * 16.f);
    return l < 31 ? l : 31;
}
__device__ __forceinline__ void prologue(const Frame& F, const Args& a) {
    LAS float* scr = (LAS float*)(F.lds + F.wave * 16384);
    const int gw = F.bid * 8 + F.wave, NGW = F.G * 8, lane = F.lane;
    unsigned char* ws = F.ws;
    const float* norm_g = a.in[2];
    constexpr int I0 = 16 * 160, I1 = 16 * 178, IO = 32 * 32, IM = 16 * 32, IC1 = 64 * 8, IC2 = 4 * 4, IP = 3 * 6;
    constexpr int NITEMS = I0 + I1 + 2 * IO + 2 * IM + 2 * IC1 + 2 * IC2 + 4 * IP;
    for (int it = gw; it < NITEMS; it += NGW) {
        int r = it;
        if (r < I0) { transpose_item<0>(a.in[6], DM, EV_LD, (bf16_t*)(ws + WS_W0), norm_g, scr, r, lane); continue; } r -= I0;
        if (r < I1) { transpose_item<1>(a.in[11], DM, OD_COLS, (bf16_t*)(ws + WS_W1), norm_g + DM, scr, r, lane); continue; } r -= I1;
        if (r < IO) { transpose_item<0>(a.in[10], DIN, DM, (bf16_t*)(ws + WS_WO0), nullptr, scr, r, lane); continue; } r -= IO;
        if (r < IO) { transpose_item<0>(a.in[17], DIN, DM, (bf16_t*)(ws + WS_WO1), nullptr, scr, r, lane); continue; } r -= IO;
        if (r < IM) { transpose_item<0>(a.in[9], DM, DM, (bf16_t*)(ws + WS_WM0), nullptr, scr, r, lane); continue; } r -= IM;
        if (r < IM) { transpose_item<0>(a.in[16], DM, DM, (bf16_t*)(ws + WS_WM1), nullptr, scr, r, lane); continue; } r -= IM;
        if (r < 2 * IC1) { const int kv = r / IC1; transpose_item<0>(a.in[13] + (size_t)kv * 4096 * 256, 4096, 256, (bf16_t*)(ws + WS_WC1) + (size_t)kv * 256 * 4096, nullptr, scr, r % IC1, lane); continue; } r -= 2 * IC1;
        if (r < 2 * IC2) { const int kv = r / IC2; transpose_item<0>(a.in[15] + (size_t)kv * 256 * 128, 256, 128, (bf16_t*)(ws + WS_WC2) + (size_t)kv * 128 * 256, nullptr, scr, r % IC2, lane); continue; } r -= 2 * IC2;
        { const int gi = r / IP; transpose_item<0>(a.in[7] + (size_t)gi * 192 * 192, 192, 192, (bf16_t*)(ws + WS_WP) + (size_t)gi * 192 * 192, nullptr, scr, r % IP, lane); }
    }
    { u32x4* p = (u32x4*)((bf16_t*)(ws + WS_W1) + (size_t)OD_COLS * DM); const int n16 = (OD_N - OD_COLS) * DM * 2 / 16;
      for (int i = F.bid * 512 + F.tid; i < n16; i += F.G * 512) p[i] = (u32x4){0u, 0u, 0u, 0u}; }
    { const float* x = a.in[0]; bf16_t* xb = (bf16_t*)(ws + WS_R); float* part = (float*)(ws + WS_PART);
      for (int m = gw; m < MTOK; m += NGW) {
          const f32x4* xr = (const f32x4*)(x + (size_t)m * DM) + lane; f32x4 v[4]; float s = 0.f;
#pragma unroll
          for (int j = 0; j < 4; ++j) { v[j] = xr[64 * j]; s += (v[j].x * v[j].x + v[j].y * v[j].y) + (v[j].z * v[j].z + v[j].w * v[j].w); }
          s = wave_sum(s);
          u32x2* o8 = (u32x2*)(xb + (size_t)m * DM) + lane;
#pragma unroll
          for (int j = 0; j < 4; ++j) o8[64 * j] = (u32x2){pk2(v[j].x, v[j].y), pk2(v[j].z, v[j].w)};
          if (lane < 16) part[(size_t)m * 16 + lane] = (lane == 0) ? s : 0.f;
      } }
    { const float* mem = a.in[1]; const float* mg = a.in[4]; bf16_t* mn = (bf16_t*)(ws + WS_MEMN);
      for (int m = gw; m < BATCH * NMEM; m += NGW) {
          const f32x4* xr = (const f32x4*)(mem + (size_t)m * DM) + lane; const f32x4* gr = (const f32x4*)mg + lane; f32x4 v[4]; float s = 0.f;
#pragma unroll
          for (int j = 0; j < 4; ++j) { v[j] = xr[64 * j]; s += (v[j].x * v[j].x + v[j].y * v[j].y) + (v[j].z * v[j].z + v[j].w * v[j].w); }
          const float rs = 1.0f / sqrtf(wave_sum(s) * (1.f / DM) + EPS);
          u32x2* o8 = (u32x2*)(mn + (size_t)m * DM) + lane;
#pragma unroll
          for (int j = 0; j < 4; ++j) { const f32x4 g = gr[64 * j]; o8[64 * j] = (u32x2){pk2(v[j].x * rs * g.x, v[j].y * rs * g.y), pk2(v[j].z * rs * g.z, v[j].w * rs * g.w)}; }
      } }
    { float* ct = (float*)(ws + WS_ROPE); float* st = ct + SEQ * 64;
      for (int i = F.bid * 512 + F.tid; i < SEQ * 64; i += F.G * 512) {
          const int s = i >> 6, f = i & 63;
          const float inv = exp2f(-((float)f * (1.f / 64.f)) * 13.287712379549449f);
          const float ang = (float)s * inv;
          const double x = (double)ang; const double kq = rint(x * 0.6366197723675814);
          double r = fma(-kq, 1.5707963267948966, x); r = fma(-kq, 6.123233995736766e-17, r);
          const double r2 = r * r;
          const double sn = r * (1.0 + r2 * (-1.0 / 6 + r2 * (1.0 / 120 + r2 * (-1.0 / 5040 + r2 * (1.0 / 362880 - r2 * (1.0 / 39916800))))));
          const double cs = 1.0 + r2 * (-0.5 + r2 * (1.0 / 24 + r2 * (-1.0 / 720 + r2 * (1.0 / 40320 - r2 * (1.0 / 3628800)))));
          const int q = ((int)kq) & 3;
          double c_, s_;
          if (q == 0) { c_ = cs; s_ = sn; } else if (q == 1) { c_ = -sn; s_ = cs; } else if (q == 2) { c_ = -cs; s_ = -sn; } else { c_ = sn; s_ = -cs; }
          ct[i] = (float)c_; st[i] = (float)s_;
      } }
    if (F.bid == 0) { float* tb = (float*)(ws + WS_MISC); const float* rb = a.in[5];
        for (int i = F.tid; i < 12 * 132; i += 512) { const int h = i / 132, r = i % 132; const int bk = r >= 128 ? 31 : t5_bucket(r); tb[i] = rb[bk * 12 + h] * LOG2E; } }
    if (F.bid < 64 && F.tid < 256) { const int kv = F.bid >> 5, j = F.bid & 31, c = F.tid; const float* pe = a.in[12] + (size_t)kv * 4096; const float* w1 = a.in[13] + (size_t)kv * 4096 * 256;
        float s = 0.f;
        for (int k = 128 * j; k < 128 * j + 128; ++k) s += pe[k] * w1[(size_t)k * 256 + c];
        ((float*)(ws + WS_MISC + 65536))[(kv * 32 + j) * 256 + c] = s; }
}

__device__ __forceinline__ void final_norm(const Frame& F, float* out, const float* part, const float* fg) {
    const int gw = F.bid * 8 + F.wave, NGW = F.G * 8, lane = F.lane;
    for (int m = gw; m < MTOK; m += NGW) {
        float ps = (lane < 16) ? part[(size_t)m * 16 + lane] : 0.f;
        float tot = 0.f;
#pragma unroll
        for (int j = 0; j < 16; ++j) tot += __shfl(ps, j);
        const float rs = 1.0f / sqrtf(tot * (1.f / DM) + EPS);
        f32x4* xr = (f32x4*)(out + (size_t)m * DM) + lane; const f32x4* gr = (const f32x4*)fg + lane;
#pragma unroll
        for (int j = 0; j < 4; ++j) { f32x4 v = xr[64 * j]; const f32x4 g = gr[64 * j]; v.x = v.x * rs * g.x; v.y = v.y * rs * g.y; v.z = v.z * rs * g.z; v.w = v.w * rs * g.w; xr[64 * j] = v; }
    }
}
__device__ __forceinline__ void fill_rstd(const Frame& F, const pg8::StaticOrder& S, const float* part) {
    LAS float* rl = (LAS float*)(F.lds + RSTD_OFF); pg8::Unit u;
    for (int i = 0; i < 12 && S.next(i, u); ++i) {
        if (F.tid < 256) { const f32x4* p = (const f32x4*)(part + ((size_t)u.pm * 256 + F.tid) * 16);
            const f32x4 a = p[0], b = p[1], c = p[2], d = p[3];
            float tot = 0.f; tot += a.x; tot += a.y; tot += a.z; tot += a.w; tot += b.x; tot += b.y; tot += b.z; tot += b.w; tot += c.x; tot += c.y; tot += c.z; tot += c.w; tot += d.x; tot += d.y; tot += d.z; tot += d.w;
            rl[i * 256 + F.tid] = 1.0f / sqrtf(tot * (1.f / DM) + EPS); }
    }
    __syncthreads();
}

constexpr int NPHASE = 12;
__global__ void __launch_bounds__(512, 2) fwd_kernel(Args args) {
    extern __shared__ __attribute__((aligned(16))) unsigned char lds_raw[];
    Frame F; F.lds = (LAS unsigned char*)lds_raw; F.tid = threadIdx.x; F.lane = F.tid & 63; F.wave = __builtin_amdgcn_readfirstlane(F.tid >> 6);
    F.G = gridDim.x; F.bid = blockIdx.x; F.ws = args.ws;
    unsigned char* ws = args.ws;
    const int lo = args.ph_lo, hi = args.ph_hi;
#define IN(k) (lo <= (k) && (k) < hi)
    { volatile LAS unsigned* mw = (volatile LAS unsigned*)(F.lds + MISC_OFF); if (F.tid < 16) mw[F.tid] = 0u; }
    __syncthreads();
    const XcdBarrier xbar = xcd_barrier_post((unsigned*)(ws + WS_CTL) + 4096, (volatile LAS unsigned*)(F.lds + MISC_OFF));
#define SEAM(k) do { if (IN(k) && IN((k) + 1)) xcd_barrier(xbar); } while (0)
    float* part = (float*)(ws + WS_PART);
    bf16_t* Z = (bf16_t*)(ws + WS_Z);
    bf16_t* HB = (bf16_t*)(ws + WS_R);

    if (IN(0)) { prologue(F, args); }
    SEAM(0);
    if (IN(1)) {
        { pg8::StaticOrder S; S.init(MTOK, EV_LD, F.G, F.bid); fill_rstd(F, S, part);
          pg8::Gemm g{HB, (const bf16_t*)(ws + WS_W0), MTOK, EV_LD, DM, DM};
          EpiIn E{Z, EV_LD, (const LAS float*)(F.lds + RSTD_OFF), EV_G / 256, -1, nullptr, 0, 0};
          pg8::gemm_phase(F.lds, g, S, E); }
        { pg8::StaticOrder S; S.init(BATCH * NMEM, DM, F.G, F.bid);
          pg8::Gemm g{(const bf16_t*)(ws + WS_MEMN), (const bf16_t*)(ws + WS_WM0), BATCH * NMEM, DM, DM, DM};
          EpiBf E{(bf16_t*)(ws + WS_MKV0), DM};
          pg8::gemm_phase(F.lds, g, S, E); }
        { pg8::StaticOrder S; S.init(BATCH * NMEM, DM, F.G, (F.bid + 128) % F.G);
          pg8::Gemm g{(const bf16_t*)(ws + WS_MEMN), (const bf16_t*)(ws + WS_WM1), BATCH * NMEM, DM, DM, DM};
          EpiBf E{(bf16_t*)(ws + WS_MKV1), DM};
          pg8::gemm_phase(F.lds, g, S, E); }
    }
    SEAM(1);
    if (IN(2)) {
        ret_a_phase(F, Z, (const float*)(ws + WS_ROPE), (const float*)(ws + WS_ROPE) + SEQ * 64, (float*)(ws + WS_R), F.bid, F.G);
        pool_phase(F, Z, (const bf16_t*)(ws + WS_WP), args.in[8], F.bid, F.G);
        mem_attn_phase(F, Z, EV_LD, EV_XQ, EV_G + 1536, (const bf16_t*)(ws + WS_MKV0), F.bid, F.G);
    }
    SEAM(2);
    if (IN(3)) ret_scan_phase(F, (float*)(ws + WS_R));
    SEAM(3);
    if (IN(4)) ret_c_phase(F, Z, (const float*)(ws + WS_R), F.bid, F.G);
    SEAM(4);
    if (IN(5)) {
        pg8::StaticOrder S; S.init(MTOK, DM, F.G, F.bid);
        pg8::Gemm g{Z + EV_G, (const bf16_t*)(ws + WS_WO0), MTOK, DM, DIN, EV_LD};
        EpiOut E{args.in[0], args.out, HB, part};
        pg8::gemm_phase(F.lds, g, S, E);
    }
    SEAM(5);
    if (IN(6)) {
        pg8::StaticOrder S; S.init(MTOK, OD_N, F.G, F.bid); fill_rstd(F, S, part);
        pg8::Gemm g{HB, (const bf16_t*)(ws + WS_W1), MTOK, OD_N, DM, DM};
        EpiIn E{Z, OD_LD, (const LAS float*)(F.lds + RSTD_OFF), OD_G / 256, OD_LD / 256, (float*)(ws + WS_GATES), 0, 0};
        pg8::gemm_phase(F.lds, g, S, E);
    }
    SEAM(6);
    if (IN(7)) {
        if (F.bid < 128) compress_phase(F, Z, (const bf16_t*)(ws + WS_WC1), (const bf16_t*)(ws + WS_WC2), args.in[14], (const float*)(ws + WS_MISC + 65536), (bf16_t*)(ws + WS_KCMP), (bf16_t*)(ws + WS_VCMP), F.bid, 128);
        else mem_attn_phase(F, Z, OD_LD, OD_XQ, OD_G + 1536, (const bf16_t*)(ws + WS_MKV1), F.bid - 128, F.G - 128);
    }
    SEAM(7);
    if (IN(8)) nsa_phase(F, Z, (const float*)(ws + WS_GATES), (const bf16_t*)(ws + WS_KCMP), (const bf16_t*)(ws + WS_VCMP), (const float*)(ws + WS_MISC));
    SEAM(8); SEAM(9);
    if (IN(10)) {
        pg8::StaticOrder S; S.init(MTOK, DM, F.G, F.bid);
        pg8::Gemm g{Z + OD_G, (const bf16_t*)(ws + WS_WO1), MTOK, DM, DIN, OD_LD};
        EpiOut E{args.out, args.out, HB, part};
        pg8::gemm_phase(F.lds, g, S, E);
    }
    SEAM(10);
    if (IN(11)) final_norm(F, args.out, part, args.in[3]);
#undef IN
#undef SEAM
}

extern "C" void kernel_launch(void* const* d_in, const int* in_sizes, int n_in, void* d_out, int out_size, void* d_ws, size_t ws_size, hipStream_t stream) {
    static int grid = 0;
    if (grid == 0) {
        if (n_in != 18 || out_size != MTOK * DM || ws_size < WS_END) { fprintf(stderr, "kernel_launch: unexpected shapes: n_in %d out %d ws %zu (need %zu)\n", n_in, out_size, ws_size, (size_t)WS_END); grid = -1; return; }
        int dev = 0, cus = 0, per_cu = 0;
        hipGetDevice(&dev); hipDeviceGetAttribute(&cus, hipDeviceAttributeMultiprocessorCount, dev);
        if (hipFuncSetAttribute((const void*)fwd_kernel, hipFuncAttributeMaxDynamicSharedMemorySize, LDS_BYTES) != hipSuccess) { fprintf(stderr, "kernel_launch: hipFuncSetAttribute failed\n"); grid = -1; return; }
        if (hipOccupancyMaxActiveBlocksPerMultiprocessor(&per_cu, (const void*)fwd_kernel, 512, LDS_BYTES) != hipSuccess || per_cu < 1) { fprintf(stderr, "kernel_launch: occupancy query says %d\n", per_cu); per_cu = 1; }
        (void)hipGetLastError();
        grid = cus;
    }
    if (grid < 0) return;
    if (hipMemsetAsync((char*)d_ws + WS_CTL, 0, CTL_BYTES, stream) != hipSuccess) { fprintf(stderr, "kernel_launch: memset failed\n"); return; }
    Args a{};
    for (int i = 0; i < 18; ++i) a.in[i] = (const float*)d_in[i];
    a.out = (float*)d_out; a.ws = (unsigned char*)d_ws; a.ph_lo = 0; a.ph_hi = NPHASE;
    void* kargs[] = {&a};
    hipError_t e = hipLaunchCooperativeKernel((const void*)fwd_kernel, dim3(grid), dim3(512), kargs, LDS_BYTES, stream);
    if (e != hipSuccess) fprintf(stderr, "kernel_launch: cooperative launch failed: %s (grid %d)\n", hipGetErrorString(e), grid);
}
```

Before: 3.289 ms.

## Restructure NSA attention with LDS DMA loads, software-pipelined QK, lazy rescale

Rewrites the NSA phase so K/V tiles are fetched straight into LDS with global_load_lds instead of staging through registers. Queries are also read from LDS. The next tile's QK^T MFMAs are interleaved with the current tile's exp and PV work. The softmax max is only rescaled when it grows past a fixed threshold (lazy rescale), which cuts exp and accumulator-rescale work at some numerical-range risk. The change also adds compile-time probe hooks (dry re-runs of phases) that are off by default.

```diff
diff --git a/kernel.hip b/kernel.hip
--- a/kernel.hip
+++ b/kernel.hip
@@ -14,6 +14,12 @@
 typedef unsigned u32x4 __attribute__((ext_vector_type(4)));
 typedef unsigned u32x2 __attribute__((ext_vector_type(2)));
 
+#ifndef PROBE_REP
+#define PROBE_REP 0
+#endif
+#ifndef PROBE_VARIANT
+#define PROBE_VARIANT 0
+#endif
 constexpr int BATCH = 8, SEQ = 4096, DM = 1024, MTOK = BATCH * SEQ, NMEM = 256, DIN = 2048;
 constexpr float EPS = 1e-6f;
 constexpr float LOG2E = 1.4426950408889634f;
@@ -273,7 +279,7 @@
     }
 };
 struct EpiOut {
-    const float* base; float* out; bf16_t* hb; float* part;
+    const float* base; float* out; bf16_t* hb; float* part; int dry;
     __device__ __forceinline__ void operator()(const f32x4 (&acc)[2][2][4][2], const pg8::Unit& u, int wr, int wc, int fr, int fq) const {
         const int row0 = u.pm * 256 + wr * 64 + fr, col0 = u.pn * 256 + wc * 32 + 8 * fq;
 #pragma unroll
@@ -286,13 +292,13 @@
                     const size_t off = row * DM + col0 + bj * 128;
                     const f32x4 b0 = *(const f32x4*)(base + off), b1 = *(const f32x4*)(base + off + 4);
                     const f32x4 v0 = acc[ai][bj][m][0] + b0, v1 = acc[ai][bj][m][1] + b1;
-                    *(f32x4*)(out + off) = v0; *(f32x4*)(out + off + 4) = v1;
+                    if (!dry) { *(f32x4*)(out + off) = v0; *(f32x4*)(out + off + 4) = v1; }
                     u32x4 w; w.x = cvt_pk_bf16(v0[0], v0[1]); w.y = cvt_pk_bf16(v0[2], v0[3]); w.z = cvt_pk_bf16(v1[0], v1[1]); w.w = cvt_pk_bf16(v1[2], v1[3]);
-                    *(u32x4*)(hb + off) = w;
+                    if (!dry) *(u32x4*)(hb + off) = w;
                     ss += (v0[0] * v0[0] + v0[1] * v0[1]) + (v0[2] * v0[2] + v0[3] * v0[3]) + (v1[0] * v1[0] + v1[1] * v1[1]) + (v1[2] * v1[2] + v1[3] * v1[3]);
                 }
                 ss += __shfl_xor(ss, 16); ss += __shfl_xor(ss, 32);
-                if (fq == 0) part[row * 16 + u.pn * 4 + wc] = ss;
+                if (fq == 0 && !dry) part[row * 16 + u.pn * 4 + wc] = ss;
             }
     }
 };
@@ -300,7 +306,7 @@
 struct Args { const float* in[18]; float* out; unsigned char* ws; int ph_lo, ph_hi; };
 struct Frame {
     LAS unsigned char* lds; int tid, lane, wave, G, bid;
-    unsigned char* ws;
+    unsigned char* ws; int dry;
 };
 #define KSWZ(row, colB) ((row) * 256 + ((colB) ^ (((row) & 7) << 4)))
 #define SBAR() __builtin_amdgcn_sched_barrier(0)
@@ -317,6 +323,16 @@
         const bf16x8 b1 = *(const LAS bf16x8*)(Ks + KSWZ(32 + r32, cb));
         p0 = __builtin_amdgcn_mfma_f32_32x32x16_bf16(b0, qr[d0], p0, 0, 0, 0);
         p1 = __builtin_amdgcn_mfma_f32_32x32x16_bf16(b1, qr[d0], p1, 0, 0, 0); }
+}
+__device__ __forceinline__ void qkt_lq(f32x16& p0, f32x16& p1, const LAS char* Ks, const LAS char* ql, int r32, int hi) {
+    p0 = f32x16{}; p1 = f32x16{};
+#pragma unroll
+    for (int d0 = 0; d0 < 8; ++d0) { const int cb = (d0 * 16 + hi * 8) * 2;
+        const bf16x8 q = *(const LAS bf16x8*)(ql + d0 * 1024);
+        const bf16x8 b0 = *(const LAS bf16x8*)(Ks + KSWZ(r32, cb));
+        const bf16x8 b1 = *(const LAS bf16x8*)(Ks + KSWZ(32 + r32, cb));
+        p0 = __builtin_amdgcn_mfma_f32_32x32x16_bf16(b0, q, p0, 0, 0, 0);
+        p1 = __builtin_amdgcn_mfma_f32_32x32x16_bf16(b1, q, p1, 0, 0, 0); }
 }
 __device__ __forceinline__ void pack_p(const f32x16& p0, const f32x16& p1, bf16x8& pa0, bf16x8& pa1, bf16x8& pa2, bf16x8& pa3) {
 #define PK4(P, BASE, OUT) do { unsigned a0 = cvt_pk_bf16(P[BASE + 0], P[BASE + 1]), a1 = cvt_pk_bf16(P[BASE + 2], P[BASE + 3]);   \
@@ -423,7 +439,7 @@
             if (j + 1 < 4) { k_write(Kl + (bo ^ 16384), ks, tid); v_write<4>(Vl + (bo ^ 16384), vs, tid); }
             __syncthreads();
         }
-        store_y<4>(Z + t * ldz + y_col + head * 128, o, 1.f / l, hi);
+        if (!F.dry) store_y<4>(Z + t * ldz + y_col + head * 128, o, 1.f / l, hi);
     }
 }
 
@@ -459,6 +475,7 @@
                 o[ob] = __builtin_amdgcn_mfma_f32_32x32x16_bf16(afrag, bfrag, o[ob], 0, 0, 0); }
         }
         bf16_t* yrow = Z + ((size_t)b * SEQ + tloc) * EV_LD + EV_G + g * 192; const float* sc = scale + g * 192;
+        if (!F.dry)
 #pragma unroll
         for (int ob = 0; ob < 6; ++ob)
 #pragma unroll
@@ -492,7 +509,7 @@
               for (int j = 0; j < 8; ++j) { const float a = bf2f((unsigned short)x1[j]), bb = bf2f((unsigned short)x2[j]); o1[j] = a * cs[j] - bb * sn[j]; o2[j] = a * sn[j] + bb * cs[j]; }
               u32x4 w1 = {cvt_pk_bf16(o1[0], o1[1]), cvt_pk_bf16(o1[2], o1[3]), cvt_pk_bf16(o1[4], o1[5]), cvt_pk_bf16(o1[6], o1[7])};
               u32x4 w2 = {cvt_pk_bf16(o2[0], o2[1]), cvt_pk_bf16(o2[2], o2[3]), cvt_pk_bf16(o2[4], o2[5]), cvt_pk_bf16(o2[6], o2[7])};
-              *(u32x4*)kp = w1; *(u32x4*)(kp + 64) = w2;
+              if (!F.dry) { *(u32x4*)kp = w1; *(u32x4*)(kp + 64) = w2; }
               u32x4 z1 = {cvt_pk_bf16(o1[0] * zeta, o1[1] * zeta), cvt_pk_bf16(o1[2] * zeta, o1[3] * zeta), cvt_pk_bf16(o1[4] * zeta, o1[5] * zeta), cvt_pk_bf16(o1[6] * zeta, o1[7] * zeta)};
               u32x4 z2 = {cvt_pk_bf16(o2[0] * zeta, o2[1] * zeta), cvt_pk_bf16(o2[2] * zeta, o2[3] * zeta), cvt_pk_bf16(o2[4] * zeta, o2[5] * zeta), cvt_pk_bf16(o2[6] * zeta, o2[7] * zeta)};
               LAS char* img = Kimg + (m >> 6) * 16384;
@@ -503,7 +520,7 @@
               for (int j = 0; j < 8; ++j) { const float a = bf2f((unsigned short)x1[j]), bb = bf2f((unsigned short)x2[j]); o1[j] = (a * cs[j] - bb * sn[j]) * 0.08838834764831845f; o2[j] = (a * sn[j] + bb * cs[j]) * 0.08838834764831845f; }
               u32x4 w1 = {cvt_pk_bf16(o1[0], o1[1]), cvt_pk_bf16(o1[2], o1[3]), cvt_pk_bf16(o1[4], o1[5]), cvt_pk_bf16(o1[6], o1[7])};
               u32x4 w2 = {cvt_pk_bf16(o2[0], o2[1]), cvt_pk_bf16(o2[2], o2[3]), cvt_pk_bf16(o2[4], o2[5]), cvt_pk_bf16(o2[6], o2[7])};
-              *(u32x4*)qp = w1; *(u32x4*)(qp + 64) = w2; }
+              if (!F.dry) { *(u32x4*)qp = w1; *(u32x4*)(qp + 64) = w2; } }
         }
 #pragma unroll
         for (int i = 0; i < 6; ++i) { const int id = tid + 512 * i, m = id / 24, c = id % 24;
@@ -529,6 +546,7 @@
             }
         float* dst = kvT + (size_t)u * RET_KV_ELEMS;
         const int r32 = lane & 31, hi = lane >> 5;
+        if (!F.dry)
 #pragma unroll
         for (int i = 0; i < 3; ++i)
 #pragma unroll
@@ -543,7 +561,7 @@
         f32x4* p = (f32x4*)(kvT + (size_t)bh * 32 * RET_KV_ELEMS) + e;
         f32x4 R = {0.f, 0.f, 0.f, 0.f};
 #pragma unroll 4
-        for (int n = 0; n < 32; ++n) { const f32x4 t = p[(size_t)n * (RET_KV_ELEMS / 4)]; p[(size_t)n * (RET_KV_ELEMS / 4)] = R; R = R * gch + t; }
+        for (int n = 0; n < 32; ++n) { const f32x4 t = p[(size_t)n * (RET_KV_ELEMS / 4)]; if (!F.dry) p[(size_t)n * (RET_KV_ELEMS / 4)] = R; R = R * gch + t; }
     }
 }
 __device__ __forceinline__ void ret_c_phase(const Frame& F, bf16_t* Z, const float* kvT, int unit_lo, int unit_step) {
@@ -598,7 +616,7 @@
         for (int i = 0; i < 3; ++i)
 #pragma unroll
             for (int r = 0; r < 16; ++r) o[i][r] = (o[i][r] - mu) * rs;
-        store_y<3>(Z + ((size_t)b * SEQ + c0 + ti) * EV_LD + EV_G + 768 + h * 192 + 32 * dvb0, o, 1.f, hi);
+        if (!F.dry) store_y<3>(Z + ((size_t)b * SEQ + c0 + ti) * EV_LD + EV_G + 768 + h * 192 + 32 * dvb0, o, 1.f, hi);
         __syncthreads();
     }
 }
@@ -668,6 +686,7 @@
 #pragma unroll
         for (int r = 0; r < 16; ++r) { p0[r] = sel ? p0[r] * C + b128 : NEGINF; p1[r] = sel ? p1[r] * C + b128 : NEGINF; }
         return; }
+    asm volatile("" : "+v"(hi), "+v"(t));
 #pragma unroll
     for (int r = 0; r < 16; ++r) {
         { const int k = crow(r, hi); const int rel = t - (kbase + kstride * k); const bool ok = sel && rel >= 0 && rel < limit && k < kvalid; const int idx = rel < 0 ? 0 : (rel > 128 ? 128 : rel);
@@ -676,167 +695,289 @@
           p1[r] = ok ? p1[r] * C + tbl[idx] : NEGINF; }
     }
 }
-constexpr int NSA_FIN_OFF = 32768, NSA_IMP_OFF = 32768, NSA_SEL_OFF = 131072, NSA_TB_OFF = NSA_SEL_OFF + 256;
-static_assert(NSA_TB_OFF + 6 * 132 * 4 <= RSTD_OFF + RSTD_BYTES, "nsa lds");
-struct LdRegs { bf16x8 k[8], v[8]; };
-__device__ __forceinline__ void ld_load(LdRegs& r, const bf16_t* kp, size_t ldk, const bf16_t* vp, size_t ldv, int lt, bool with_v) {
-    asm volatile("" : "+v"(lt));
-#pragma unroll
-    for (int i = 0; i < 8; ++i) { const int c = lt + 128 * i, row = c >> 4, cc = (c & 15) * 8; r.k[i] = *(const bf16x8*)(kp + (size_t)row * ldk + cc); }
-    if (with_v) {
-#pragma unroll
-        for (int i = 0; i < 8; ++i) { const int c = lt + 128 * i, row = c >> 4, cc = (c & 15) * 8; r.v[i] = *(const bf16x8*)(vp + (size_t)row * ldv + cc); } }
-}
-__device__ __forceinline__ void ld_write(LAS char* Kl, LAS char* Vl, const LdRegs& r, int lt, bool with_v) {
-    asm volatile("" : "+v"(lt));
-#pragma unroll
-    for (int i = 0; i < 8; ++i) { const int c = lt + 128 * i, row = c >> 4, cc = (c & 15); *(LAS bf16x8*)(Kl + KSWZ(row, cc * 16)) = r.k[i]; }
-    if (with_v) {
-#pragma unroll
-        for (int i = 0; i < 8; ++i) { const int c = lt + 128 * i, row = c >> 4, cc = (c & 15); *(LAS bf16x8*)(Vl + v_st<4>(row, cc * 8)) = r.v[i]; } }
-}
+__device__ __forceinline__ void dma_k(LAS char* Kslot, const bf16_t* kp, size_t ld, int lw  , int lane) {
+    asm volatile("" : "+v"(lane));
+#pragma unroll
+    for (int i = 0; i < 8; ++i) { const int pc = lw * 8 + i, row = pc * 4 + (lane >> 4), ch = (lane & 15) ^ (row & 7);
+        __builtin_amdgcn_global_load_lds((const unsigned*)(kp + (size_t)row * ld + ch * 8), (LAS unsigned*)(Kslot + pc * 1024), 16, 0, 0); }
+}
+__device__ __forceinline__ void dma_v(LAS char* Vslot, const bf16_t* vp, size_t ld, int lw, int lane) {
+    asm volatile("" : "+v"(lane));
+#pragma unroll
+    for (int i = 0; i < 8; ++i) { const int pc = lw * 8 + i, cblk = 2 * (pc & 1) + (lane >> 5), kk = (pc >> 1) * 8 + ((lane & 31) >> 2), k = (kk & ~0xC) | ((kk & 4) << 1) | ((kk & 8) >> 1), c = cblk * 32 + (lane & 3) * 8;
+        __builtin_amdgcn_global_load_lds((const unsigned*)(vp + (size_t)k * ld + c), (LAS unsigned*)(Vslot + pc * 1024), 16, 0, 0); }
+}
+constexpr float NSA_THR = 6.0f;
+template <int MODE>
+__device__ __forceinline__ void acc_step(bf16_t* arow, bf16_t* yrow, const f32x16 (&o)[4], float sc, int hi, bool dry) {
+#pragma unroll
+    for (int d0 = 0; d0 < 4; ++d0)
+#pragma unroll
+        for (int rg = 0; rg < 4; ++rg) { const int c = 32 * d0 + 8 * rg + 4 * hi; u32x2* ap = (u32x2*)(arow + c);
+            float v0 = o[d0][4 * rg] * sc, v1 = o[d0][4 * rg + 1] * sc, v2 = o[d0][4 * rg + 2] * sc, v3 = o[d0][4 * rg + 3] * sc;
+            if (MODE >= 1) { const u32x2 a = *ap; v0 += __builtin_bit_cast(float, a.x << 16); v1 += __builtin_bit_cast(float, a.x & 0xffff0000u); v2 += __builtin_bit_cast(float, a.y << 16); v3 += __builtin_bit_cast(float, a.y & 0xffff0000u); }
+            if (MODE == 2) { u32x2* yp = (u32x2*)(yrow + c); const u32x2 g = *yp;
+                v0 *= __builtin_bit_cast(float, g.x << 16); v1 *= __builtin_bit_cast(float, g.x & 0xffff0000u); v2 *= __builtin_bit_cast(float, g.y << 16); v3 *= __builtin_bit_cast(float, g.y & 0xffff0000u);
+                if (!dry) *yp = (u32x2){cvt_pk_bf16(v0, v1), cvt_pk_bf16(v2, v3)}; }
+            else *ap = (u32x2){cvt_pk_bf16(v0, v1), cvt_pk_bf16(v2, v3)}; }
+}
+#define NSA_PK4(P, BASE, OUT) do { unsigned a0_ = cvt_pk_bf16(P[BASE + 0], P[BASE + 1]), a1_ = cvt_pk_bf16(P[BASE + 2], P[BASE + 3]);   \
+    unsigned b0_ = cvt_pk_bf16(P[BASE + 4], P[BASE + 5]), b1_ = cvt_pk_bf16(P[BASE + 6], P[BASE + 7]);                              \
+    auto r0_ = __builtin_amdgcn_permlane32_swap(a0_, b0_, false, false); auto r1_ = __builtin_amdgcn_permlane32_swap(a1_, b1_, false, false); \
+    u32x4 w_ = {r0_[0], r1_[0], r0_[1], r1_[1]}; OUT = __builtin_bit_cast(bf16x8, w_); } while (0)
+struct TileInfo { int blk; bool far; };
+template <int TYPE> __device__ __forceinline__ TileInfo tile_info(int blk, int s0) {
+    TileInfo ti; ti.blk = blk; const int kb = 64 * blk;
+    if (TYPE == 0) ti.far = s0 - (kb + 63) >= 128;
+    else if (TYPE == 1) ti.far = (s0 - (kb + 63) >= 128) && (s0 + 31 - kb < 512);
+    else ti.far = (blk < 3) && (s0 - (16 * (kb + 63) + 31) >= 128);
+    return ti;
+}
+template <int TYPE> __device__ __forceinline__ void near_post(f32x16& P0, f32x16& P1, int blk, int t, float m, const LAS float* tbl, int hi) {
+    const float NEGINF = -__builtin_inff(); const int kb = 64 * blk;
+    asm volatile("" : "+v"(hi), "+v"(t));
+#pragma unroll
+    for (int r = 0; r < 16; ++r) {
+        if ((r & 3) == 0) SBAR();
+#pragma unroll
+        for (int half = 0; half < 2; ++half) { const int k = kb + 32 * half + crow(r, hi); int rel; bool ok;
+            if (TYPE >= 2) { rel = t - (16 * k + 31); ok = rel >= 0 && k < 255; } else { rel = t - k; ok = rel >= 0 && (TYPE == 0 || rel < 512); }
+            const int idx = rel < 0 ? 0 : (rel > 128 ? 128 : rel);
+            if (half) P1[r] = ok ? P1[r] + (tbl[idx] - m) : NEGINF; else P0[r] = ok ? P0[r] + (tbl[idx] - m) : NEGINF; }
+    }
+}
+template <int TYPE>
+__device__ __forceinline__ void nsa_step(f32x16& C0, f32x16& C1, bool csel, int cblk, f32x16& N0, f32x16& N1, const LAS char* Kn, int vbc, bool has_next, TileInfo tn, bool nsel,
+                                         const LAS char* ql, float& m, float& alc, float& l, f32x16 (&o)[4], float b128, int t, const LAS float* tbl, LAS unsigned* impr, int r32, int hi) {
+    bf16x8 pa0, pa1, pa2, pa3; float ps = 0.f;
+    SBAR();
+#define IMP_ADD(P, gq, J) do { const float own_ = 2.f * (P[4 * gq] + P[4 * gq + 1] + P[4 * gq + 2]) + P[4 * gq + 3]; \
+        __hip_atomic_fetch_add(impr + 16 * cblk + hi + (J), (unsigned)(own_ * 67108864.f + 0.5f), __ATOMIC_RELAXED, __HIP_MEMORY_SCOPE_WORKGROUP); \
+        __hip_atomic_fetch_add(impr + 16 * cblk + hi + (J) + 1, (unsigned)(P[4 * gq + 3] * 67108864.f + 0.5f), __ATOMIC_RELAXED, __HIP_MEMORY_SCOPE_WORKGROUP); } while (0)
+#define SM2_SLICE(d) do { C1[2 * d] = __builtin_amdgcn_exp2f(C1[2 * d]); C1[2 * d + 1] = __builtin_amdgcn_exp2f(C1[2 * d + 1]); \
+        if (TYPE != 2) ps += (C0[2 * d] + C0[2 * d + 1]) + (C1[2 * d] + C1[2 * d + 1]); \
+        if (TYPE != 3) { if (d == 2) NSA_PK4(C0, 0, pa0); if (d == 4) NSA_PK4(C0, 8, pa1); if (d == 6) NSA_PK4(C1, 0, pa2); } \
+        if (TYPE == 2 && (d & 1)) { IMP_ADD(C0, (d >> 1), 2 * (d >> 1)); IMP_ADD(C1, (d >> 1), 8 + 2 * (d >> 1)); } } while (0)
+    if (has_next) {
+        { const float ib = tn.far ? b128 - m : 0.f;
+#pragma unroll
+          for (int r = 0; r < 16; ++r) { N0[r] = ib; N1[r] = ib; } }
+#pragma unroll
+        for (int d = 0; d < 8; ++d) {
+            const int cb = (d * 16 + hi * 8) * 2; const bf16x8 qf = *(const LAS bf16x8*)(ql + d * 1024), kf0 = *(const LAS bf16x8*)(Kn + KSWZ(r32, cb)), kf1 = *(const LAS bf16x8*)(Kn + KSWZ(32 + r32, cb));
+            N0 = __builtin_amdgcn_mfma_f32_32x32x16_bf16(kf0, qf, N0, 0, 0, 0);
+            N1 = __builtin_amdgcn_mfma_f32_32x32x16_bf16(kf1, qf, N1, 0, 0, 0);
+            SM2_SLICE(d);
+            SBAR();
+        }
+    } else {
+#pragma unroll
+        for (int d = 0; d < 8; ++d) SM2_SLICE(d);
+    }
+#undef SM2_SLICE
+#undef IMP_ADD
+    if (TYPE != 3) NSA_PK4(C1, 8, pa3);
+    if (TYPE == 0 && !__all(csel)) {
+        const unsigned km = csel ? 0xffffffffu : 0u; ps = csel ? ps : 0.f;
+        u32x4 w0 = __builtin_bit_cast(u32x4, pa0), w1 = __builtin_bit_cast(u32x4, pa1), w2 = __builtin_bit_cast(u32x4, pa2), w3 = __builtin_bit_cast(u32x4, pa3);
+        w0 &= km; w1 &= km; w2 &= km; w3 &= km;
+        pa0 = __builtin_bit_cast(bf16x8, w0); pa1 = __builtin_bit_cast(bf16x8, w1); pa2 = __builtin_bit_cast(bf16x8, w2); pa3 = __builtin_bit_cast(bf16x8, w3); }
+    if (TYPE != 2) { ps = xhalf_sum(ps); l = l * alc + ps; }
+    SBAR();
+    float aln = 1.f;
+    if (TYPE != 3) pv_one<4, 0>(o[0], vbc, pa0, pa1, pa2, pa3);
+    if (has_next && !tn.far) near_post<TYPE>(N0, N1, tn.blk, t, m, tbl, hi);
+    SBAR();
+    if (TYPE != 3) pv_one<4, 1>(o[1], vbc, pa0, pa1, pa2, pa3);
+    float pmax = -__builtin_inff();
+    if (TYPE != 2 && has_next) {
+#pragma unroll
+        for (int r = 0; r < 16; ++r) pmax = fmaxf(pmax, fmaxf(N0[r], N1[r]));
+        pmax = xhalf_max(pmax); if (TYPE == 0) pmax = nsel ? pmax : -__builtin_inff(); }
+    SBAR();
+    if (TYPE != 3) pv_one<4, 2>(o[2], vbc, pa0, pa1, pa2, pa3);
+    if (TYPE != 2 && has_next && __any(pmax > NSA_THR)) {
+        const float dl = fmaxf(pmax, 0.f); m += dl; aln = __builtin_amdgcn_exp2f(-dl);
+#pragma unroll
+        for (int r = 0; r < 16; ++r) { N0[r] -= dl; N1[r] -= dl; } }
+    SBAR();
+    if (TYPE != 3) pv_one<4, 3>(o[3], vbc, pa0, pa1, pa2, pa3);
+    if (has_next) {
+#pragma unroll
+        for (int r = 0; r < 16; ++r) N0[r] = __builtin_amdgcn_exp2f(N0[r]); }
+    SBAR();
+    if (TYPE < 2 && __any(aln != 1.f)) {
+#pragma unroll
+        for (int d = 0; d < 4; ++d)
+#pragma unroll
+            for (int r = 0; r < 16; ++r) o[d][r] *= aln; }
+    alc = aln;
+}
+template <int TYPE>
+__device__ __forceinline__ void nsa_branch_compute(const LAS char* Kl, int vb, const LAS int* tl, int n, const LAS char* ql, int t, int s0, unsigned long long mymask, const LAS float* tbl,
+                                                   float& m, float& l, f32x16 (&o)[4], LAS unsigned* impr, int r32, int hi, bool nocompute) {
+    float alc = 1.f; l = 0.f;
+    if (TYPE != 3) {
+#pragma unroll
+        for (int d = 0; d < 4; ++d) o[d] = f32x16{}; }
+    f32x16 pA0, pA1, pB0, pB1;
+    if (nocompute) { l = 1.f; __syncthreads(); for (int i = 0; i < n; ++i) __syncthreads(); __syncthreads(); return; }
+    const float b128 = tbl[128];
+    __syncthreads();
+    TileInfo ta = tile_info<TYPE>(tl[0], s0), tb_; bool sa = (TYPE == 0) ? ((mymask >> ta.blk) & 1ull) != 0ull : true, sb = true;
+    {
+        qkt_lq(pA0, pA1, Kl, ql, r32, hi);
+        if (ta.far) {
+#pragma unroll
+            for (int r = 0; r < 16; ++r) { pA0[r] += b128; pA1[r] += b128; } }
+        else near_post<TYPE>(pA0, pA1, ta.blk, t, 0.f, tbl, hi);
+        if (TYPE != 2) {
+            float pmax = -__builtin_inff();
+#pragma unroll
+            for (int r = 0; r < 16; ++r) pmax = fmaxf(pmax, fmaxf(pA0[r], pA1[r]));
+            pmax = xhalf_max(pmax); if (TYPE == 0) pmax = sa ? pmax : -__builtin_inff();
+            m = (pmax == -__builtin_inff()) ? 0.f : pmax; }
+#pragma unroll
+        for (int r = 0; r < 16; ++r) { pA0[r] = __builtin_amdgcn_exp2f(pA0[r] - m); pA1[r] -= m; } }
+    for (int i = 0; i < n; i += 2) {
+        __syncthreads();
+        { const bool hn = i + 1 < n; tb_ = tile_info<TYPE>(hn ? tl[i + 1] : 0, s0); sb = (TYPE == 0) ? ((mymask >> tb_.blk) & 1ull) != 0ull : true;
+          nsa_step<TYPE>(pA0, pA1, sa, ta.blk, pB0, pB1, Kl + 16384, vb, hn, tb_, sb, ql, m, alc, l, o, b128, t, tbl, impr, r32, hi); }
+        if (i + 1 >= n) break;
+        __syncthreads();
+        { const bool hn = i + 2 < n; ta = tile_info<TYPE>(hn ? tl[i + 2] : 0, s0); sa = (TYPE == 0) ? ((mymask >> ta.blk) & 1ull) != 0ull : true;
+          nsa_step<TYPE>(pB0, pB1, sb, tb_.blk, pA0, pA1, Kl, vb + 16384, hn, ta, sa, ql, m, alc, l, o, b128, t, tbl, impr, r32, hi); }
+    }
+    __syncthreads();
+}
+__device__ __forceinline__ void nsa_cmp_pass2(const LAS char* Kl, int vb, int n, const LAS char* ql, int t, int s0, const LAS float* tbl, float m2, f32x16 (&o)[4], LAS unsigned* impr, int r32, int hi) {
+#pragma unroll
+    for (int d = 0; d < 4; ++d) o[d] = f32x16{};
+    bf16x8 pa0, pa1, pa2, pa3;
+    const float b128 = tbl[128];
+#define CMP_TILE(j, Kslot) do { f32x16 p0_, p1_; qkt_lq(p0_, p1_, Kslot, ql, r32, hi); const TileInfo ti_ = tile_info<2>(j, s0); \
+        if (ti_.far) { const float ib_ = b128 - m2; _Pragma("unroll") for (int r = 0; r < 16; ++r) { p0_[r] = __builtin_amdgcn_exp2f(p0_[r] + ib_); p1_[r] = __builtin_amdgcn_exp2f(p1_[r] + ib_); } } \
+        else { near_post<2>(p0_, p1_, j, t, m2, tbl, hi); _Pragma("unroll") for (int r = 0; r < 16; ++r) { p0_[r] = __builtin_amdgcn_exp2f(p0_[r]); p1_[r] = __builtin_amdgcn_exp2f(p1_[r]); } } \
+        _Pragma("unroll") for (int gq = 0; gq < 4; ++gq) { \
+            { const float own_ = 2.f * (p0_[4 * gq] + p0_[4 * gq + 1] + p0_[4 * gq + 2]) + p0_[4 * gq + 3]; \
+              __hip_atomic_fetch_add(impr + 16 * (j) + hi + 2 * gq, (unsigned)(own_ * 67108864.f + 0.5f), __ATOMIC_RELAXED, __HIP_MEMORY_SCOPE_WORKGROUP); \
+              __hip_atomic_fetch_add(impr + 16 * (j) + hi + 2 * gq + 1, (unsigned)(p0_[4 * gq + 3] * 67108864.f + 0.5f), __ATOMIC_RELAXED, __HIP_MEMORY_SCOPE_WORKGROUP); } \
+            { const float own_ = 2.f * (p1_[4 * gq] + p1_[4 * gq + 1] + p1_[4 * gq + 2]) + p1_[4 * gq + 3]; \
+              __hip_atomic_fetch_add(impr + 16 * (j) + hi + 8 + 2 * gq, (unsigned)(own_ * 67108864.f + 0.5f), __ATOMIC_RELAXED, __HIP_MEMORY_SCOPE_WORKGROUP); \
+              __hip_atomic_fetch_add(impr + 16 * (j) + hi + 8 + 2 * gq + 1, (unsigned)(p1_[4 * gq + 3] * 67108864.f + 0.5f), __ATOMIC_RELAXED, __HIP_MEMORY_SCOPE_WORKGROUP); } } \
+        pack_p(p0_, p1_, pa0, pa1, pa2, pa3); } while (0)
+    __syncthreads();
+    CMP_TILE(0, Kl);
+    for (int i = 0; i < n; ++i) {
+        __syncthreads();
+        pv_all<4>(o, vb + (i & 1) * 16384, pa0, pa1, pa2, pa3);
+        if (i + 1 < n) CMP_TILE(i + 1, Kl + ((i + 1) & 1) * 16384);
+    }
+    __syncthreads();
+#undef CMP_TILE
+}
+__device__ __forceinline__ void nsa_branch_load(LAS char* Kl, LAS char* Vl, const LAS int* tl, int n, const bf16_t* kbase, const bf16_t* vbase, size_t ld, bool with_v, int lw, int lane, bool noload) {
+    if (noload) { __syncthreads(); for (int s = 0; s < n; ++s) __syncthreads(); __syncthreads(); return; }
+    dma_k(Kl, kbase + (size_t)tl[0] * 64 * ld, ld, lw, lane);
+    __syncthreads();
+    for (int s = 0; s < n; ++s) {
+        if (s + 1 < n) dma_k(Kl + ((s + 1) & 1) * 16384, kbase + (size_t)tl[s + 1] * 64 * ld, ld, lw, lane);
+        if (with_v) dma_v(Vl + (s & 1) * 16384, vbase + (size_t)tl[s] * 64 * ld, ld, lw, lane);
+        __syncthreads();
+    }
+    __syncthreads();
+}
+__device__ __forceinline__ void nsa_topk(const LAS unsigned* imp, LAS unsigned long long* selm, int wave, int lane, int s0) {
+    const int cur = s0 >> 6;
+    for (int i = 0; i < 4; ++i) { const int tt = wave * 4 + i, tq = s0 + tt;
+        unsigned v = imp[tt * 65 + lane] + 1u;
+        const bool forced = (lane == 0) || (lane == cur) || (lane == cur - 1), future = lane * 64 > tq;
+        v = forced ? 0xffffffffu : (future ? 0u : v);
+        int rank = 0;
+#pragma unroll
+        for (int j = 0; j < 64; ++j) { const unsigned vj = (unsigned)__builtin_amdgcn_readlane((int)v, j); rank += (vj > v || (vj == v && j < lane)) ? 1 : 0; }
+        unsigned long long msk = __ballot(rank < 8);
+        msk &= (2ull << cur) - 1ull;
+        if (lane == 0) selm[tt] = msk; }
+}
+__device__ __forceinline__ unsigned long long nsa_union(unsigned long long mymask) {
+    unsigned lo = (unsigned)mymask, hi32 = (unsigned)(mymask >> 32);
+#pragma unroll
+    for (int off = 1; off < 32; off <<= 1) { lo |= __shfl_xor(lo, off); hi32 |= __shfl_xor(hi32, off); }
+    return ((unsigned long long)(unsigned)__builtin_amdgcn_readfirstlane(hi32) << 32) | (unsigned)__builtin_amdgcn_readfirstlane(lo);
+}
+constexpr int NSA_Q_OFF = 65536, NSA_IMP_OFF = NSA_Q_OFF + 6 * 8192, NSA_LIST_OFF = NSA_IMP_OFF + 32 * 65 * 4, NSA_SEL_OFF = NSA_LIST_OFF + 96 * 4, NSA_TB_OFF = NSA_SEL_OFF + 256;
+static_assert(NSA_TB_OFF + 12 * 132 * 4 <= 131072, "nsa lds");
 __device__ __forceinline__ void nsa_phase(const Frame& F, bf16_t* Z, const float* gates, const bf16_t* kcmp, const bf16_t* vcmp, const float* tbias) {
-    const int tid = F.tid, lane = F.lane, wave = F.wave, r32 = lane & 31, hi = lane >> 5, lt = tid - 384;
-    LAS char* Kl = (LAS char*)F.lds; LAS char* Vl = Kl + 16384;
-    LAS float* imp = (LAS float*)(Kl + NSA_IMP_OFF); LAS unsigned long long* selm = (LAS unsigned long long*)(Kl + NSA_SEL_OFF); LAS float* tb = (LAS float*)(Kl + NSA_TB_OFF);
+    const int wave = F.wave;
+    LAS char* Kl = (LAS char*)F.lds; LAS char* Vl = Kl + 32768;
+    LAS unsigned* imp = (LAS unsigned*)(Kl + NSA_IMP_OFF); LAS unsigned long long* selm = (LAS unsigned long long*)(Kl + NSA_SEL_OFF); LAS float* tb = (LAS float*)(Kl + NSA_TB_OFF);
+    LAS int* tls = (LAS int*)(Kl + NSA_LIST_OFF); LAS int* tlw = tls + 72; LAS int* tlc = tls + 88;
     const bool cw = wave < 6;
-    LAS float* finw = (LAS float*)(Kl + NSA_FIN_OFF) + wave * 4096 + lane;
-    const int vb = lds_addr(Vl) + v_rd_base(lane);
+    for (int i = F.tid; i < 12 * 132; i += 512) tb[i] = tbias[i];
+    if (F.tid < 4) tlc[F.tid] = F.tid;
     for (int round = 0; round < 8; ++round) {
+        int tid = F.tid; asm volatile("" : "+v"(tid));
+        const int lane = tid & 63, r32 = lane & 31, hi = lane >> 5;
         const int rank = round * 256 + ((round & 1) ? (255 - F.bid) : F.bid);
         if (F.bid >= 256) break;
         const int qt = 127 - (rank >> 4), bg = rank & 15, b = bg >> 1, g = bg & 1, s0 = qt * 32, t = s0 + r32;
-        const int head = cw ? wave : 0, hg = g * 6 + head;
-        const bf16_t* zb = Z + (size_t)b * SEQ * OD_LD;
+        bf16_t* zb = Z + (size_t)b * SEQ * OD_LD;
         const bf16_t* kc = kcmp + (size_t)bg * 256 * 128; const bf16_t* vc = vcmp + (size_t)bg * 256 * 128;
         const int jmax = (s0 >> 4) > 254 ? 254 : (s0 >> 4), ntc = (jmax >> 6) + 1, cur = s0 >> 6;
-        for (int i = tid; i < 6 * 32 * 65; i += 512) imp[i] = 0.f;
-        for (int i = tid; i < 6 * 132; i += 512) tb[i] = tbias[g * 6 * 132 + i];
-        const LAS float* tbl = tb + head * 132;
-        const float* gp = gates + ((size_t)b * SEQ + t) * GATE_LD + hg;
-        bf16x8 qr[8]; f32x16 o[4] = {};
+        const int jt0 = (s0 - 511) < 0 ? 0 : (s0 - 511) >> 6, ntw = cur - jt0 + 1;
+        for (int i = tid; i < 32 * 65; i += 512) imp[i] = 0u;
         if (cw) {
-            q_load(qr, zb + (size_t)t * OD_LD + OD_Q + hg * 128, hi);
-            float m = -1e30f, l = 0.f;
-            for (int j = 0; j < ntc; ++j) {
-                __syncthreads();
-                { f32x16 p0, p1; qkt(p0, p1, Kl, qr, r32, hi);
-                  nsa_post(p0, p1, t, 16 * 64 * j + 31, 16, 1 << 30, true, 255 - 64 * j, tbl, hi, false);
-                  float pmax = p0[0];
-#pragma unroll
-                  for (int r = 1; r < 16; ++r) pmax = fmaxf(pmax, p0[r]);
-#pragma unroll
-                  for (int r = 0; r < 16; ++r) pmax = fmaxf(pmax, p1[r]);
-                  pmax = xhalf_max(pmax); const float mn = fmaxf(m, pmax); float ps = 0.f;
-#pragma unroll
-                  for (int r = 0; r < 16; ++r) ps += __builtin_amdgcn_exp2f(p0[r] - mn) + __builtin_amdgcn_exp2f(p1[r] - mn);
-                  ps = xhalf_sum(ps); l = l * __builtin_amdgcn_exp2f(m - mn) + ps; m = mn; }
-                __syncthreads(); }
-            const float inv_l = (l > 0.f && t >= 31) ? 1.0f / l : 0.f;
-            for (int j = 0; j < ntc; ++j) {
-                __syncthreads();
-                { f32x16 p0, p1; qkt(p0, p1, Kl, qr, r32, hi);
-                  nsa_post(p0, p1, t, 16 * 64 * j + 31, 16, 1 << 30, true, 255 - 64 * j, tbl, hi, false);
-#pragma unroll
-                  for (int r = 0; r < 16; ++r) { p0[r] = __builtin_amdgcn_exp2f(p0[r] - m) * inv_l; p1[r] = __builtin_amdgcn_exp2f(p1[r] - m) * inv_l; }
-                  LAS float* ip = imp + (head * 32 + r32) * 65 + 16 * j + hi;
-#pragma unroll
-                  for (int gq = 0; gq < 4; ++gq) {
-                      { const float own = 2.f * (p0[4 * gq] + p0[4 * gq + 1] + p0[4 * gq + 2]) + p0[4 * gq + 3]; const int J = 2 * gq;
-                        __hip_atomic_fetch_add(ip + J, own, __ATOMIC_RELAXED, __HIP_MEMORY_SCOPE_WORKGROUP); __hip_atomic_fetch_add(ip + J + 1, p0[4 * gq + 3], __ATOMIC_RELAXED, __HIP_MEMORY_SCOPE_WORKGROUP); }
-                      { const float own = 2.f * (p1[4 * gq] + p1[4 * gq + 1] + p1[4 * gq + 2]) + p1[4 * gq + 3]; const int J = 8 + 2 * gq;
-                        __hip_atomic_fetch_add(ip + J, own, __ATOMIC_RELAXED, __HIP_MEMORY_SCOPE_WORKGROUP); __hip_atomic_fetch_add(ip + J + 1, p1[4 * gq + 3], __ATOMIC_RELAXED, __HIP_MEMORY_SCOPE_WORKGROUP); }
-                  }
-                  bf16x8 pa0, pa1, pa2, pa3; pack_p(p0, p1, pa0, pa1, pa2, pa3);
-                  pv_all<4>(o, vb, pa0, pa1, pa2, pa3); }
-                __syncthreads(); }
+            const int head = wave, hg = g * 6 + head;
+            const int vb = lds_addr(Vl) + v_rd_base(lane);
+            const LAS float* tbl = tb + hg * 132;
+#define NSA_AROW(tv) (zb + (size_t)(tv) * OD_LD + OD_Q + hg * 128)
+#define NSA_GATE(tv, c) (gates[((size_t)b * SEQ + (tv)) * GATE_LD + hg + 12 * (c)])
+            const LAS char* ql = Kl + NSA_Q_OFF + wave * 8192 + lane * 16;
+            LAS unsigned* impr = imp + r32 * 65;
+            f32x16 o[4];
+            {
+                bf16x8 qr[8]; q_load(qr, NSA_AROW(t), hi);
+#pragma unroll
+                for (int d0 = 0; d0 < 8; ++d0) { constexpr float C = 0.08838834764831845f * LOG2E; u32x4 w = __builtin_bit_cast(u32x4, qr[d0]);
+                    w.x = cvt_pk_bf16(__builtin_bit_cast(float, w.x << 16) * C, __builtin_bit_cast(float, w.x & 0xffff0000u) * C); w.y = cvt_pk_bf16(__builtin_bit_cast(float, w.y << 16) * C, __builtin_bit_cast(float, w.y & 0xffff0000u) * C);
+                    w.z = cvt_pk_bf16(__builtin_bit_cast(float, w.z << 16) * C, __builtin_bit_cast(float, w.z & 0xffff0000u) * C); w.w = cvt_pk_bf16(__builtin_bit_cast(float, w.w << 16) * C, __builtin_bit_cast(float, w.w & 0xffff0000u) * C);
+                    *(LAS u32x4*)(Kl + NSA_Q_OFF + wave * 8192 + lane * 16 + d0 * 1024) = w; } }
+            float m = 0.f, l = 0.f;
+            nsa_branch_compute<3>(Kl, vb, tlc, ntc, ql, t, s0, 0ull, tbl, m, l, o, impr, r32, hi, false);
+            float m2 = (l > 0.f && t >= 31) ? m + __builtin_amdgcn_logf(l) : __builtin_inff();
+            nsa_cmp_pass2(Kl, vb, ntc, ql, t, s0, tbl, m2, o, impr, r32, hi);
+            { int tv = t; asm volatile("" : "+v"(tv)); acc_step<0>(NSA_AROW(tv), nullptr, o, NSA_GATE(tv, 0), hi, false); }
+            nsa_topk(imp, selm, wave, lane, s0);
+            __syncthreads();
+            const unsigned long long mymask = selm[r32]; const unsigned long long uni = nsa_union(mymask);
+            const int ns = __builtin_popcountll(uni);
+            __syncthreads();
+            float lb = 1.f, mb;
+            if (!(PROBE_VARIANT == 4 && F.dry)) {
+            nsa_branch_compute<0>(Kl, vb, tls, ns, ql, t, s0, mymask, tbl, mb, lb, o, impr, r32, hi, PROBE_VARIANT == 2 && F.dry);
+            { int tv = t; asm volatile("" : "+v"(tv)); acc_step<1>(NSA_AROW(tv), nullptr, o, NSA_GATE(tv, 1) / lb, hi, false); }
+            nsa_branch_compute<1>(Kl, vb, tlw, ntw, ql, t, s0, mymask, tbl, mb, lb, o, impr, r32, hi, PROBE_VARIANT == 2 && F.dry);
+            }
+            { int tv = t; asm volatile("" : "+v"(tv)); acc_step<2>(NSA_AROW(tv), Z + ((size_t)b * SEQ + tv) * OD_LD + OD_G + hg * 128, o, NSA_GATE(tv, 2) / lb, hi, F.dry != 0); }
+#undef NSA_AROW
+#undef NSA_GATE
         } else {
-            LdRegs lr;
-            ld_load(lr, kc, 128, vc, 128, lt, false);
-            for (int j = 0; j < ntc; ++j) { ld_write(Kl, Vl, lr, lt, false); __syncthreads();
-                if (j + 1 < ntc) ld_load(lr, kc + (size_t)(j + 1) * 64 * 128, 128, vc, 128, lt, false);
-                __syncthreads(); }
-            ld_load(lr, kc, 128, vc, 128, lt, true);
-            for (int j = 0; j < ntc; ++j) { ld_write(Kl, Vl, lr, lt, true); __syncthreads();
-                if (j + 1 < ntc) ld_load(lr, kc + (size_t)(j + 1) * 64 * 128, 128, vc + (size_t)(j + 1) * 64 * 128, 128, lt, true);
-                __syncthreads(); }
-        }
-        for (int i = 0; i < 4; ++i) { const int tt = wave * 4 + i, tq = s0 + tt;
-            float v = 0.f;
-#pragma unroll
-            for (int h = 0; h < 6; ++h) v += imp[(h * 32 + tt) * 65 + lane];
-            const bool forced = (lane == 0) || (lane == cur) || (lane == cur - 1), future = lane * 64 > tq;
-            v = forced ? 1e30f : (future ? -1e30f : v);
-            unsigned long long msk = 0ull;
-            for (int k = 0; k < 8; ++k) { float bv = v; int bi = lane;
-#pragma unroll
-                for (int off = 1; off < 64; off <<= 1) { const float ov = __shfl_xor(bv, off); const int oi = __shfl_xor(bi, off); if (ov > bv || (ov == bv && oi < bi)) { bv = ov; bi = oi; } }
-                msk |= 1ull << bi; if (lane == bi) v = -__builtin_inff(); }
-            msk &= (2ull << cur) - 1ull;
-            if (lane == 0) selm[tt] = msk; }
-        __syncthreads();
-        const unsigned long long mymask = selm[r32]; unsigned long long uni;
-        { unsigned lo = (unsigned)mymask, hi32 = (unsigned)(mymask >> 32);
-#pragma unroll
-          for (int off = 1; off < 32; off <<= 1) { lo |= __shfl_xor(lo, off); hi32 |= __shfl_xor(hi32, off); }
-          uni = ((unsigned long long)(unsigned)__builtin_amdgcn_readfirstlane(hi32) << 32) | (unsigned)__builtin_amdgcn_readfirstlane(lo); }
-        const int jt0 = (s0 - 511) < 0 ? 0 : (s0 - 511) >> 6, ntw = cur - jt0 + 1;
-        if (cw) {
-            { const float g_cmp = gp[0];
-#pragma unroll
-              for (int d = 0; d < 4; ++d)
-#pragma unroll
-                  for (int r = 0; r < 16; ++r) finw[(d * 16 + r) * 64] = g_cmp * o[d][r]; }
-            { float ms = -1e30f, ls = 0.f;
-#pragma unroll
-              for (int d = 0; d < 4; ++d) o[d] = f32x16{};
-              unsigned long long rem = uni;
-              while (rem != 0ull) { const int J = __builtin_ctzll(rem); rem &= rem - 1;
-                  __syncthreads();
-                  const bool sel = (mymask >> J) & 1ull;
-                  if (__any(sel)) { f32x16 p0, p1; qkt(p0, p1, Kl, qr, r32, hi);
-                      nsa_post(p0, p1, t, 64 * J, 1, 1 << 30, sel, 64, tbl, hi, s0 - (64 * J + 63) >= 128);
-                      softmax_step<4>(p0, p1, ms, ls, o);
-                      bf16x8 pa0, pa1, pa2, pa3; pack_p(p0, p1, pa0, pa1, pa2, pa3);
-                      pv_all<4>(o, vb, pa0, pa1, pa2, pa3); }
-                  __syncthreads(); }
-              const float sc = gp[12] / ls;
-#pragma unroll
-              for (int d = 0; d < 4; ++d)
-#pragma unroll
-                  for (int r = 0; r < 16; ++r) finw[(d * 16 + r) * 64] += sc * o[d][r]; }
-            { float mw = -1e30f, lw = 0.f;
-#pragma unroll
-              for (int d = 0; d < 4; ++d) o[d] = f32x16{};
-              for (int j = 0; j < ntw; ++j) { const int kb0 = (jt0 + j) * 64;
-                  __syncthreads();
-                  { f32x16 p0, p1; qkt(p0, p1, Kl, qr, r32, hi);
-                    nsa_post(p0, p1, t, kb0, 1, 512, true, 64, tbl, hi, (s0 - (kb0 + 63) >= 128) && (s0 + 31 - kb0 < 512));
-                    softmax_step<4>(p0, p1, mw, lw, o);
-                    bf16x8 pa0, pa1, pa2, pa3; pack_p(p0, p1, pa0, pa1, pa2, pa3);
-                    pv_all<4>(o, vb, pa0, pa1, pa2, pa3); }
-                  __syncthreads(); }
-              const float sc = gp[24] / lw;
-#pragma unroll
-              for (int d = 0; d < 4; ++d)
-#pragma unroll
-                  for (int r = 0; r < 16; ++r) o[d][r] = finw[(d * 16 + r) * 64] + sc * o[d][r];
-              store_y<4>(Z + ((size_t)b * SEQ + t) * OD_LD + OD_G + hg * 128, o, 1.f, hi); }
-        } else {
-            LdRegs lr;
-            { unsigned long long rem = uni; int J = __builtin_ctzll(rem); rem &= rem - 1;
-              ld_load(lr, zb + (size_t)J * 64 * OD_LD + OD_KS + g * 128, OD_LD, zb + (size_t)J * 64 * OD_LD + OD_VS + g * 128, OD_LD, lt, true);
-              for (;;) { ld_write(Kl, Vl, lr, lt, true); __syncthreads();
-                  const bool more = rem != 0ull;
-                  if (more) { J = __builtin_ctzll(rem); rem &= rem - 1;
-                      ld_load(lr, zb + (size_t)J * 64 * OD_LD + OD_KS + g * 128, OD_LD, zb + (size_t)J * 64 * OD_LD + OD_VS + g * 128, OD_LD, lt, true); }
-                  __syncthreads();
-                  if (!more) break; } }
-            ld_load(lr, zb + (size_t)jt0 * 64 * OD_LD + OD_KW + g * 128, OD_LD, zb + (size_t)jt0 * 64 * OD_LD + OD_VW + g * 128, OD_LD, lt, true);
-            for (int j = 0; j < ntw; ++j) { const int kb0 = (jt0 + j) * 64;
-                ld_write(Kl, Vl, lr, lt, true); __syncthreads();
-                if (j + 1 < ntw) ld_load(lr, zb + (size_t)(kb0 + 64) * OD_LD + OD_KW + g * 128, OD_LD, zb + (size_t)(kb0 + 64) * OD_LD + OD_VW + g * 128, OD_LD, lt, true);
-                __syncthreads(); }
+            const int lw = wave - 6;
+            nsa_branch_load(Kl, Vl, tlc, ntc, kc, vc, 128, false, lw, lane, false);
+            nsa_branch_load(Kl, Vl, tlc, ntc, kc, vc, 128, true, lw, lane, false);
+            nsa_topk(imp, selm, wave, lane, s0);
+            __syncthreads();
+            const unsigned long long uni = nsa_union(selm[r32]);
+            const int ns = __builtin_popcountll(uni);
+            if (wave == 7) {
+                if (lane == 0) { unsigned long long rem = uni; int k = 0; while (rem) { tls[k++] = __builtin_ctzll(rem); rem &= rem - 1; } }
+                if (lane < ntw) tlw[lane] = jt0 + lane; }
+            __syncthreads();
+            if (!(PROBE_VARIANT == 4 && F.dry)) {
+            nsa_branch_load(Kl, Vl, tls, ns, zb + OD_KS + g * 128, zb + OD_VS + g * 128, OD_LD, true, lw, lane, (PROBE_VARIANT == 1 || PROBE_VARIANT == 3) && F.dry);
+            nsa_branch_load(Kl, Vl, tlw, ntw, zb + OD_KW + g * 128, zb + OD_VW + g * 128, OD_LD, true, lw, lane, (PROBE_VARIANT == 1 || PROBE_VARIANT == 3) && F.dry);
+            }
         }
         __syncthreads();
     }
@@ -940,7 +1081,7 @@
         const float rs = 1.0f / sqrtf(tot * (1.f / DM) + EPS);
         f32x4* xr = (f32x4*)(out + (size_t)m * DM) + lane; const f32x4* gr = (const f32x4*)fg + lane;
 #pragma unroll
-        for (int j = 0; j < 4; ++j) { f32x4 v = xr[64 * j]; const f32x4 g = gr[64 * j]; v.x = v.x * rs * g.x; v.y = v.y * rs * g.y; v.z = v.z * rs * g.z; v.w = v.w * rs * g.w; xr[64 * j] = v; }
+        for (int j = 0; j < 4; ++j) { f32x4 v = xr[64 * j]; const f32x4 g = gr[64 * j]; v.x = v.x * rs * g.x; v.y = v.y * rs * g.y; v.z = v.z * rs * g.z; v.w = v.w * rs * g.w; if (!F.dry) xr[64 * j] = v; }
     }
 }
 __device__ __forceinline__ void fill_rstd(const Frame& F, const pg8::StaticOrder& S, const float* part) {
@@ -958,7 +1099,7 @@
 __global__ void __launch_bounds__(512, 2) fwd_kernel(Args args) {
     extern __shared__ __attribute__((aligned(16))) unsigned char lds_raw[];
     Frame F; F.lds = (LAS unsigned char*)lds_raw; F.tid = threadIdx.x; F.lane = F.tid & 63; F.wave = __builtin_amdgcn_readfirstlane(F.tid >> 6);
-    F.G = gridDim.x; F.bid = blockIdx.x; F.ws = args.ws;
+    F.G = gridDim.x; F.bid = blockIdx.x; F.ws = args.ws; F.dry = 0;
     unsigned char* ws = args.ws;
     const int lo = args.ph_lo, hi = args.ph_hi;
 #define IN(k) (lo <= (k) && (k) < hi)
@@ -970,9 +1111,10 @@
     bf16_t* Z = (bf16_t*)(ws + WS_Z);
     bf16_t* HB = (bf16_t*)(ws + WS_R);
 
-    if (IN(0)) { prologue(F, args); }
+#define PHASE(k, ...) if (IN(k)) { { F.dry = 0; __VA_ARGS__ } if ((PROBE_REP >> (k)) & 1) { xcd_barrier(xbar); F.dry = 1; __VA_ARGS__ } }
+    PHASE(0, prologue(F, args);)
     SEAM(0);
-    if (IN(1)) {
+    PHASE(1,
         { pg8::StaticOrder S; S.init(MTOK, EV_LD, F.G, F.bid); fill_rstd(F, S, part);
           pg8::Gemm g{HB, (const bf16_t*)(ws + WS_W0), MTOK, EV_LD, DM, DM};
           EpiIn E{Z, EV_LD, (const LAS float*)(F.lds + RSTD_OFF), EV_G / 256, -1, nullptr, 0, 0};
@@ -985,47 +1127,48 @@
           pg8::Gemm g{(const bf16_t*)(ws + WS_MEMN), (const bf16_t*)(ws + WS_WM1), BATCH * NMEM, DM, DM, DM};
           EpiBf E{(bf16_t*)(ws + WS_MKV1), DM};
           pg8::gemm_phase(F.lds, g, S, E); }
-    }
+    )
     SEAM(1);
-    if (IN(2)) {
+    PHASE(2,
         ret_a_phase(F, Z, (const float*)(ws + WS_ROPE), (const float*)(ws + WS_ROPE) + SEQ * 64, (float*)(ws + WS_R), F.bid, F.G);
         pool_phase(F, Z, (const bf16_t*)(ws + WS_WP), args.in[8], F.bid, F.G);
         mem_attn_phase(F, Z, EV_LD, EV_XQ, EV_G + 1536, (const bf16_t*)(ws + WS_MKV0), F.bid, F.G);
-    }
+    )
     SEAM(2);
-    if (IN(3)) ret_scan_phase(F, (float*)(ws + WS_R));
+    PHASE(3, ret_scan_phase(F, (float*)(ws + WS_R));)
     SEAM(3);
-    if (IN(4)) ret_c_phase(F, Z, (const float*)(ws + WS_R), F.bid, F.G);
+    PHASE(4, ret_c_phase(F, Z, (const float*)(ws + WS_R), F.bid, F.G);)
     SEAM(4);
-    if (IN(5)) {
+    PHASE(5,
         pg8::StaticOrder S; S.init(MTOK, DM, F.G, F.bid);
         pg8::Gemm g{Z + EV_G, (const bf16_t*)(ws + WS_WO0), MTOK, DM, DIN, EV_LD};
-        EpiOut E{args.in[0], args.out, HB, part};
+        EpiOut E{args.in[0], args.out, HB, part, F.dry};
         pg8::gemm_phase(F.lds, g, S, E);
-    }
+    )
     SEAM(5);
-    if (IN(6)) {
+    PHASE(6,
         pg8::StaticOrder S; S.init(MTOK, OD_N, F.G, F.bid); fill_rstd(F, S, part);
         pg8::Gemm g{HB, (const bf16_t*)(ws + WS_W1), MTOK, OD_N, DM, DM};
         EpiIn E{Z, OD_LD, (const LAS float*)(F.lds + RSTD_OFF), OD_G / 256, OD_LD / 256, (float*)(ws + WS_GATES), 0, 0};
         pg8::gemm_phase(F.lds, g, S, E);
-    }
+    )
     SEAM(6);
-    if (IN(7)) {
+    PHASE(7,
         if (F.bid < 128) compress_phase(F, Z, (const bf16_t*)(ws + WS_WC1), (const bf16_t*)(ws + WS_WC2), args.in[14], (const float*)(ws + WS_MISC + 65536), (bf16_t*)(ws + WS_KCMP), (bf16_t*)(ws + WS_VCMP), F.bid, 128);
         else mem_attn_phase(F, Z, OD_LD, OD_XQ, OD_G + 1536, (const bf16_t*)(ws + WS_MKV1), F.bid - 128, F.G - 128);
-    }
+    )
     SEAM(7);
-    if (IN(8)) nsa_phase(F, Z, (const float*)(ws + WS_GATES), (const bf16_t*)(ws + WS_KCMP), (const bf16_t*)(ws + WS_VCMP), (const float*)(ws + WS_MISC));
+    PHASE(8, nsa_phase(F, Z, (const float*)(ws + WS_GATES), (const bf16_t*)(ws + WS_KCMP), (const bf16_t*)(ws + WS_VCMP), (const float*)(ws + WS_MISC));)
     SEAM(8); SEAM(9);
-    if (IN(10)) {
+    PHASE(10,
         pg8::StaticOrder S; S.init(MTOK, DM, F.G, F.bid);
         pg8::Gemm g{Z + OD_G, (const bf16_t*)(ws + WS_WO1), MTOK, DM, DIN, OD_LD};
-        EpiOut E{args.out, args.out, HB, part};
+        EpiOut E{args.out, args.out, HB, part, F.dry};
         pg8::gemm_phase(F.lds, g, S, E);
-    }
+    )
     SEAM(10);
-    if (IN(11)) final_norm(F, args.out, part, args.in[3]);
+    PHASE(11, final_norm(F, args.out, part, args.in[3]);)
+#undef PHASE
 #undef IN
 #undef SEAM
 }
```

Result: faster. 3.041 ms (-7.5%).
